# Kernel tuning notes

Measured on AMD Instinct MI355X. Metric: run time of the kernel, lower is better.

The kernel has to match this reference:

```python
"""Hybrid decoder block: parallel head groups (HGRN2 gated linear recurrence + Mamba-2 SSD)
sharing one combined input projection and one output projection, sandwich RMSNorm around
the mixer and around a dense SwiGLU FFN.

Inputs : x (BATCH, SEQ, D_MODEL) float32 plus per-layer parameters stacked on a leading DEPTH axis.
Output : (BATCH, SEQ, D_MODEL)
"""
import math
import jax, jax.numpy as jnp
from jax import lax

D_MODEL = 2048
BATCH = 2
SEQ = 8192
DEPTH = 1

HG_HEADS = 8
HG_DK = 128
HG_DV = 128
HG_KEY = HG_HEADS * HG_DK
HG_VAL = HG_HEADS * HG_DV
HG_CHUNK = 64
SSD_HEADS = 16
SSD_HEADDIM = 64
SSD_WIDTH = SSD_HEADS * SSD_HEADDIM
SSD_GROUPS = 2
SSD_HPG = SSD_HEADS // SSD_GROUPS
SSD_STATE = 128
SSD_CONV = 4
SSD_CHUNK = 128
SSD_CONV_DIM = SSD_WIDTH + 2 * SSD_GROUPS * SSD_STATE
D_MIX = HG_VAL + SSD_WIDTH
D_FF = ((8 * D_MODEL + 3 * 256 - 1) // (3 * 256)) * 256
NORM_EPS = 1e-6
IN_SPLITS = (HG_KEY, HG_KEY, HG_VAL, HG_VAL, SSD_WIDTH, SSD_CONV_DIM, SSD_HEADS)
N_IN = HG_KEY * 2 + HG_VAL * 2 + SSD_WIDTH + SSD_CONV_DIM + SSD_HEADS


def _split_points():
    pts, acc = [], 0
    for s in IN_SPLITS[:-1]:
        acc += s
        pts.append(acc)
    return pts


def rms_norm(x, w):
    xf = x.astype(jnp.float32)
    y = xf * lax.rsqrt(jnp.mean(xf * xf, axis=-1, keepdims=True) + NORM_EPS)
    return (y * w.astype(jnp.float32)).astype(x.dtype)


def group_rms_norm(x, w, n_groups):
    xf = x.astype(jnp.float32)
    shp = xf.shape
    xg = xf.reshape(shp[:-1] + (n_groups, shp[-1] // n_groups))
    xg = xg * lax.rsqrt(jnp.mean(xg * xg, axis=-1, keepdims=True) + NORM_EPS)
    return xg.reshape(shp) * w.astype(jnp.float32)


def hgrn2_mixer(q_raw, f_raw, i_in, g_in, lb, norm_w):
    """HGRN2: f = lb + (1-lb) sigmoid(.), S_t = diag(f_t) S_{t-1} + (1-f_t) i_t^T, o_t = S_t^T q_t.
    Chunkwise: exact pairwise intra-chunk decays, state carried across chunks by lax.scan."""
    bsz, seqlen, _ = q_raw.shape
    nc = seqlen // HG_CHUNK
    q = jax.nn.silu(q_raw.astype(jnp.float32)) * (HG_DK ** -0.5)
    forget = lb + (1.0 - lb) * jax.nn.sigmoid(f_raw.astype(jnp.float32))
    log_f = jnp.log(forget)
    k = 1.0 - forget
    v = i_in.astype(jnp.float32)

    def to_chunks(t, d):
        return t.reshape(bsz, nc, HG_CHUNK, HG_HEADS, d).transpose(1, 0, 3, 2, 4)

    causal = jnp.tril(jnp.ones((HG_CHUNK, HG_CHUNK), dtype=bool))

    def step(S, inp):
        qc, kc, vc, gc = inp
        b = jnp.cumsum(gc, axis=2)
        rel = jnp.where(causal[:, :, None], b[:, :, :, None, :] - b[:, :, None, :, :], -jnp.inf)
        scores = jnp.sum(qc[:, :, :, None, :] * kc[:, :, None, :, :] * jnp.exp(rel), axis=-1)
        o = (jnp.einsum('bhts,bhsv->bhtv', scores, vc)
             + jnp.einsum('bhtk,bhkv->bhtv', qc * jnp.exp(b), S))
        b_last = b[:, :, -1, :]
        S_new = (S * jnp.exp(b_last)[..., None]
                 + jnp.einsum('bhsk,bhsv->bhkv', kc * jnp.exp(b_last[:, :, None, :] - b), vc))
        return S_new, o

    S0 = jnp.zeros((bsz, HG_HEADS, HG_DK, HG_DV), jnp.float32)
    _, o = lax.scan(step, S0, (to_chunks(q, HG_DK), to_chunks(k, HG_DK),
                               to_chunks(v, HG_DV), to_chunks(log_f, HG_DK)))
    o = o.transpose(1, 0, 3, 2, 4).reshape(bsz, seqlen, HG_VAL)
    o = group_rms_norm(o, norm_w, HG_HEADS) * jax.nn.silu(g_in.astype(jnp.float32))
    return o.astype(q_raw.dtype)


def causal_depthwise_conv(u, w, b):
    ch = u.shape[-1]
    out = lax.conv_general_dilated(u, w[:, None, :].astype(u.dtype), window_strides=(1,),
                                   padding=[(SSD_CONV - 1, 0)],
                                   dimension_numbers=('NWC', 'WIO', 'NWC'),
                                   feature_group_count=ch)
    return out + b.astype(u.dtype)


def ssd_chunked(x, a, Bm, Cm):
    """Mamba-2 SSD with scalar per-head decay, chunked form.
    x (B,L,G,Hg,P) already multiplied by dt; a (B,L,G,Hg) = dt*A; Bm, Cm (B,L,G,N)."""
    bsz, seqlen = x.shape[:2]
    nc = seqlen // SSD_CHUNK
    x = x.reshape(bsz, nc, SSD_CHUNK, SSD_GROUPS, SSD_HPG, SSD_HEADDIM)
    a = a.reshape(bsz, nc, SSD_CHUNK, SSD_GROUPS, SSD_HPG)
    Bm = Bm.reshape(bsz, nc, SSD_CHUNK, SSD_GROUPS, SSD_STATE)
    Cm = Cm.reshape(bsz, nc, SSD_CHUNK, SSD_GROUPS, SSD_STATE)
    a_cs = jnp.cumsum(a, axis=2)
    tril = jnp.tril(jnp.ones((SSD_CHUNK, SSD_CHUNK), dtype=bool))
    seg = jnp.where(tril[:, :, None, None], a_cs[:, :, :, None] - a_cs[:, :, None, :], -jnp.inf)
    decay_in = jnp.exp(seg)
    cb = jnp.einsum('bctgn,bcsgn->bctsg', Cm, Bm)
    y_diag = jnp.einsum('bctsgh,bcsghp->bctghp', cb[..., None] * decay_in, x)
    decay_states = jnp.exp(a_cs[:, :, -1:] - a_cs)
    states = jnp.einsum('bcsgn,bcsghp->bcghpn', Bm, x * decay_states[..., None])
    states = jnp.concatenate([jnp.zeros_like(states[:, :1]), states], axis=1)
    chunk_tot = jnp.pad(a_cs[:, :, -1], ((0, 0), (1, 0), (0, 0), (0, 0)))
    cs2 = jnp.cumsum(chunk_tot, axis=1)
    trilc = jnp.tril(jnp.ones((nc + 1, nc + 1), dtype=bool))
    seg_c = jnp.where(trilc[:, :, None, None], cs2[:, :, None] - cs2[:, None, :], -jnp.inf)
    new_states = jnp.einsum('bzcgh,bcghpn->bzghpn', jnp.exp(seg_c), states)
    prev = new_states[:, :-1]
    y_off = jnp.einsum('bctgn,bcghpn->bctghp', Cm, prev) * jnp.exp(a_cs)[..., None]
    return (y_diag + y_off).reshape(bsz, seqlen, SSD_GROUPS, SSD_HPG, SSD_HEADDIM)


def ssd_mixer(z, xbc, dt_raw, conv_w, conv_b, dt_bias, a_log, d_skip, norm_w):
    bsz, seqlen, _ = z.shape
    xbc = jax.nn.silu(causal_depthwise_conv(xbc, conv_w, conv_b)).astype(jnp.float32)
    xs = xbc[..., :SSD_WIDTH].reshape(bsz, seqlen, SSD_GROUPS, SSD_HPG, SSD_HEADDIM)
    Bm = xbc[..., SSD_WIDTH:SSD_WIDTH + SSD_GROUPS * SSD_STATE].reshape(bsz, seqlen, SSD_GROUPS, SSD_STATE)
    Cm = xbc[..., SSD_WIDTH + SSD_GROUPS * SSD_STATE:].reshape(bsz, seqlen, SSD_GROUPS, SSD_STATE)
    dt = jax.nn.softplus(dt_raw.astype(jnp.float32) + dt_bias.astype(jnp.float32))
    dt = dt.reshape(bsz, seqlen, SSD_GROUPS, SSD_HPG)
    A = -jnp.exp(a_log.astype(jnp.float32)).reshape(SSD_GROUPS, SSD_HPG)
    y = ssd_chunked(xs * dt[..., None], dt * A, Bm, Cm)
    y = y + d_skip.astype(jnp.float32).reshape(SSD_GROUPS, SSD_HPG)[:, :, None] * xs
    y = y.reshape(bsz, seqlen, SSD_WIDTH)
    y = group_rms_norm(y * jax.nn.silu(z.astype(jnp.float32)), norm_w, SSD_GROUPS)
    return y.astype(z.dtype)


def setup_inputs(seed: int = 0) -> dict:
    key = jax.random.key(seed)
    ks = jax.random.split(key, 20)
    f32 = jnp.float32

    def nrm(k, shape, scale):
        return jax.random.normal(k, shape, f32) * scale

    x = nrm(ks[0], (BATCH, SEQ, D_MODEL), 1.0)
    pre_mix_norm_w = 1.0 + nrm(ks[1], (DEPTH, D_MODEL), 0.02)
    w_in = nrm(ks[2], (DEPTH, D_MODEL, N_IN), D_MODEL ** -0.5)
    lb_logits = nrm(ks[3], (DEPTH + 1, HG_KEY), 0.5)
    conv_w = nrm(ks[4], (DEPTH, SSD_CONV, SSD_CONV_DIM), SSD_CONV ** -0.5)
    conv_b = nrm(ks[5], (DEPTH, SSD_CONV_DIM), 0.02)
    dt0 = jnp.exp(jax.random.uniform(ks[6], (DEPTH, SSD_HEADS), f32, math.log(1e-3), math.log(1e-1)))
    dt_bias = dt0 + jnp.log(-jnp.expm1(-dt0))
    a_log = jnp.log(jax.random.uniform(ks[7], (DEPTH, SSD_HEADS), f32, 1.0, 16.0))
    d_skip = 1.0 + nrm(ks[8], (DEPTH, SSD_HEADS), 0.1)
    hgrn_norm_w = 1.0 + nrm(ks[9], (DEPTH, HG_VAL), 0.02)
    ssd_norm_w = 1.0 + nrm(ks[10], (DEPTH, SSD_WIDTH), 0.02)
    w_out = nrm(ks[11], (DEPTH, D_MIX, D_MODEL), D_MIX ** -0.5)
    post_mix_norm_w = 1.0 + nrm(ks[12], (DEPTH, D_MODEL), 0.02)
    pre_ffn_norm_w = 1.0 + nrm(ks[13], (DEPTH, D_MODEL), 0.02)
    w_gate = nrm(ks[14], (DEPTH, D_MODEL, D_FF), D_MODEL ** -0.5)
    w_up = nrm(ks[15], (DEPTH, D_MODEL, D_FF), D_MODEL ** -0.5)
    w_down = nrm(ks[16], (DEPTH, D_FF, D_MODEL), D_FF ** -0.5)
    post_ffn_norm_w = 1.0 + nrm(ks[17], (DEPTH, D_MODEL), 0.02)
    return {"x": x, "pre_mix_norm_w": pre_mix_norm_w, "w_in": w_in, "lb_logits": lb_logits,
            "conv_w": conv_w, "conv_b": conv_b, "dt_bias": dt_bias, "a_log": a_log,
            "d_skip": d_skip, "hgrn_norm_w": hgrn_norm_w, "ssd_norm_w": ssd_norm_w,
            "w_out": w_out, "post_mix_norm_w": post_mix_norm_w, "pre_ffn_norm_w": pre_ffn_norm_w,
            "w_gate": w_gate, "w_up": w_up, "w_down": w_down, "post_ffn_norm_w": post_ffn_norm_w}


def reference(x, pre_mix_norm_w, w_in, lb_logits, conv_w, conv_b, dt_bias, a_log, d_skip,
              hgrn_norm_w, ssd_norm_w, w_out, post_mix_norm_w, pre_ffn_norm_w,
              w_gate, w_up, w_down, post_ffn_norm_w):
    lb_all = jnp.cumsum(jax.nn.softmax(lb_logits.astype(jnp.float32), axis=0), axis=0)
    split_pts = _split_points()
    for l in range(DEPTH):
        h = rms_norm(x, pre_mix_norm_w[l])
        proj = jnp.einsum('bld,dn->bln', h, w_in[l])
        q_raw, f_raw, i_in, g_in, z, xbc, dt_raw = jnp.split(proj, split_pts, axis=-1)
        o_a = hgrn2_mixer(q_raw, f_raw, i_in, g_in, lb_all[l], hgrn_norm_w[l])
        o_b = ssd_mixer(z, xbc, dt_raw, conv_w[l], conv_b[l], dt_bias[l], a_log[l],
                        d_skip[l], ssd_norm_w[l])
        mix = jnp.einsum('blm,md->bld', jnp.concatenate([o_a, o_b], axis=-1), w_out[l])
        x = x + rms_norm(mix, post_mix_norm_w[l])
        h = rms_norm(x, pre_ffn_norm_w[l])
        hid = jax.nn.silu(jnp.einsum('bld,df->blf', h, w_gate[l])) * jnp.einsum('bld,df->blf', h, w_up[l])
        ff = jnp.einsum('blf,fd->bld', hid, w_down[l])
        x = x + rms_norm(ff, post_ffn_norm_w[l])
    return x
```

## Files before the change

kernel.hip:

```cpp
#include <hip/hip_runtime.h>
#include <hip/hip_cooperative_groups.h>
#include <cstdio>
#include <cstdint>
namespace cg = cooperative_groups;
namespace pg8 {
#define PG8_LAS __attribute__((address_space(3)))
typedef unsigned short bf16_t;
typedef short bf16x8 __attribute__((ext_vector_type(8)));
typedef float f32x4 __attribute__((ext_vector_type(4)));
typedef unsigned u32x4 __attribute__((ext_vector_type(4)));
constexpr int BM = 256, BK = 64, HALF = 128, HTB = HALF * BK * 2  , STAGE_BYTES = 8 * HTB, NXCD = 8, WGM = 8;

__host__ __device__ __forceinline__ int lds_byte(int r, int c) { const int st = (r >> 4) * 2 + (c >> 5), rr = r & 15, cc = c & 31, ob = rr * 64 + cc * 2; return st * 1024 + (ob ^ (((ob >> 9) & 1) << 5)); }
__host__ __device__ __forceinline__ void stage_rc(int b, int& R, int& C) { const int st = b / 1024, sb = b % 1024, swz = sb ^ (((sb >> 9) & 1) << 5); R = (st >> 1) * 16 + swz / 64; C = (st & 1) * 32 + (swz % 64) / 2; }
__host__ __device__ __forceinline__ int perm32(int rho) { const int n = rho >> 4, i = rho & 15; return 8 * (i >> 2) + 4 * n + (i & 3); }

struct Unit { int pm, pn; };
struct Gemm { const bf16_t* A; const bf16_t* Bt; int M, N, K; };

struct StaticOrder {
    int nM, nN, nwg, G, c;
    __host__ __device__ void init(int M, int N, int G_, int c_) { nM = M / BM; nN = N / BM; nwg = nM * nN; G = G_; c = c_; }
    __host__ __device__ bool next(int i, Unit& u) const {
        const long L = (long)i * G + c; if (L >= nwg) return false;
        int wgid = (int)L; { const int q = nwg / NXCD, r = nwg % NXCD, xcd = wgid % NXCD, off = wgid / NXCD; wgid = (xcd < r ? xcd * (q + 1) : r * (q + 1) + (xcd - r) * q) + off; }
        const int nig = WGM * nN, gid = wgid / nig, fm = gid * WGM, gsz = (nM - fm) < WGM ? (nM - fm) : WGM;
        u.pm = fm + ((wgid % nig) % gsz); u.pn = (wgid % nig) / gsz; return true;
    }
    __device__ __forceinline__ void a_ready(const Unit&) const {}
    __device__ __forceinline__ void done(const Unit&) const {}
};

__device__ __forceinline__ unsigned cvt_pk_bf16(float lo, float hi) { unsigned r; asm volatile("v_cvt_pk_bf16_f32 %0, %1, %2" : "=v"(r) : "v"(lo), "v"(hi)); return r; }
struct EpiBf16 {
    static constexpr bool PERM = true, AFTER_DRAIN = false;
    bf16_t* O; int ldc;
    __device__ __forceinline__ void operator()(const f32x4 (&acc)[2][2][4][2], const Unit& u, int wr, int wc, int fr, int fq) const {
        const int row0 = u.pm * BM + wr * 64 + fr; const int col0 = u.pn * BM + wc * 32 + 8 * fq;
#pragma unroll
        for (int ai = 0; ai < 2; ++ai)
#pragma unroll
            for (int m = 0; m < 4; ++m) { bf16_t* rowp = O + (size_t)(row0 + ai * HALF + m * 16) * ldc + col0;
#pragma unroll
                for (int bj = 0; bj < 2; ++bj) { const f32x4 v0 = acc[ai][bj][m][0], v1 = acc[ai][bj][m][1];
                    u32x4 w; w.x = cvt_pk_bf16(v0[0], v0[1]); w.y = cvt_pk_bf16(v0[2], v0[3]); w.z = cvt_pk_bf16(v1[0], v1[1]); w.w = cvt_pk_bf16(v1[2], v1[3]);
                    *(u32x4*)(rowp + bj * HALF) = w; } }
    }
};
__device__ __forceinline__ float silu_f(float v) { return v / (1.0f + __expf(-v)); }
struct EpiSwiglu {
    static constexpr bool PERM = true, AFTER_DRAIN = false;
    bf16_t* O; int ldc;
    __device__ __forceinline__ void operator()(const f32x4 (&acc)[2][2][4][2], const Unit& u, int wr, int wc, int fr, int fq) const {
        const int row0 = u.pm * BM + wr * 64 + fr; const int col0 = u.pn * HALF + wc * 32 + 8 * fq;
#pragma unroll
        for (int ai = 0; ai < 2; ++ai)
#pragma unroll
            for (int m = 0; m < 4; ++m) { bf16_t* rowp = O + (size_t)(row0 + ai * HALF + m * 16) * ldc + col0;
                const f32x4 g0 = acc[ai][0][m][0], g1 = acc[ai][0][m][1], u0 = acc[ai][1][m][0], u1 = acc[ai][1][m][1];
                u32x4 w; w.x = cvt_pk_bf16(silu_f(g0[0]) * u0[0], silu_f(g0[1]) * u0[1]); w.y = cvt_pk_bf16(silu_f(g0[2]) * u0[2], silu_f(g0[3]) * u0[3]);
                w.z = cvt_pk_bf16(silu_f(g1[0]) * u1[0], silu_f(g1[1]) * u1[1]); w.w = cvt_pk_bf16(silu_f(g1[2]) * u1[2], silu_f(g1[3]) * u1[3]);
                *(u32x4*)rowp = w; }
    }
};

template <class Epi, class Sched, bool ALIGN_EPI = false, bool SP2 = false>
__device__ __forceinline__ void gemm_phase(PG8_LAS unsigned char* lds, const Gemm g, const Sched& S, const Epi& E) {
    const int tid = threadIdx.x, wid = __builtin_amdgcn_readfirstlane(tid >> 6), lane = tid & 63, wr = wid >> 2, wc = wid & 3, fr = lane & 15, fq = lane >> 4;
    const int K = g.K, nt = K / BK;
    unsigned voffA[2], voffB[2];
#pragma unroll
    for (int i = 0; i < 2; ++i) { int R, C; stage_rc(tid * 16 + i * 8192, R, C); const int Rb = Epi::PERM ? ((R & ~31) + perm32(R & 31)) : R;
        voffA[i] = (unsigned)(R * K + C) * 2u; voffB[i] = (unsigned)(Rb * K + C) * 2u; }
    const size_t kstep = (size_t)(BK * 2);
    const size_t hstep = (size_t)HALF * K * 2;
    const size_t tstep = 2 * hstep;
    const unsigned ldsw = (unsigned)wid * 1024u;
    const int aoff = lds_byte(wr * 64 + fr, fq * 8), boff = lds_byte(wc * 32 + fr, fq * 8);
#define PG8_SA(b, h) (((b) * 2 + (h)) * HTB)
#define PG8_SB(b, h) ((4 + (b) * 2 + (h)) * HTB)
#define PG8_STAGE(bufoff, gbase, voff) do { _Pragma("unroll") for (int _i = 0; _i < 2; ++_i) \
        __builtin_amdgcn_global_load_lds((const unsigned*)((const char*)(gbase) + (voff)[_i]), (PG8_LAS unsigned*)(lds + (bufoff) + ldsw + _i * 8192), 16, 0, 0); } while (0)
#define PG8_LDA(dst, b, h) do { _Pragma("unroll") for (int m = 0; m < 4; ++m) _Pragma("unroll") for (int k = 0; k < 2; ++k) dst[m][k] = *(const PG8_LAS bf16x8*)(lds + PG8_SA(b, h) + aoff + m * 2048 + k * 1024); } while (0)
#define PG8_LDB(dst, b, h) do { _Pragma("unroll") for (int n = 0; n < 2; ++n) _Pragma("unroll") for (int k = 0; k < 2; ++k) dst[n][k] = *(const PG8_LAS bf16x8*)(lds + PG8_SB(b, h) + boff + n * 2048 + k * 1024); } while (0)
#define PG8_MMA(ai, bj, At, Bt) do { __builtin_amdgcn_s_setprio(1); _Pragma("unroll") for (int m = 0; m < 4; ++m) _Pragma("unroll") for (int n = 0; n < 2; ++n) _Pragma("unroll") for (int k = 0; k < 2; ++k) \
        acc[ai][bj][m][n] = __builtin_amdgcn_mfma_f32_16x16x32_bf16(Bt[n][k], At[m][k], acc[ai][bj][m][n], 0, 0, 0); __builtin_amdgcn_s_setprio(0); } while (0)
#define PG8_WAIT_V(n) asm volatile("s_waitcnt vmcnt(" #n ")" ::: "memory")
#define PG8_WAIT_L(n) asm volatile("s_waitcnt lgkmcnt(" #n ")" ::: "memory")
#define PG8_BAR __builtin_amdgcn_s_barrier()
#define PG8_SCHED __builtin_amdgcn_sched_barrier(0)
    Unit cur, nxt; int ui = 0;
    if (!S.next(0, cur)) return;
    f32x4 acc[2][2][4][2];
#pragma unroll
    for (int a = 0; a < 2; ++a)
#pragma unroll
        for (int b = 0; b < 2; ++b)
#pragma unroll
            for (int m = 0; m < 4; ++m)
#pragma unroll
                for (int n = 0; n < 2; ++n) acc[a][b][m][n] = (f32x4){0.f, 0.f, 0.f, 0.f};
    bf16x8 At[4][2], B0[2][2], B1[2][2];
    const char* cA = (const char*)g.A + (size_t)cur.pm * tstep; const char* cB = (const char*)g.Bt + (size_t)cur.pn * tstep;
    S.a_ready(cur);
    if constexpr (SP2) {
        PG8_STAGE(PG8_SB(0, 0), cB, voffB); PG8_STAGE(PG8_SB(0, 1), cB + hstep, voffB); PG8_STAGE(PG8_SA(0, 0), cA, voffA); PG8_STAGE(PG8_SA(0, 1), cA + hstep, voffA);
        if (wr == 1) PG8_BAR;
        PG8_WAIT_V(2); PG8_BAR;
        PG8_STAGE(PG8_SB(1, 0), cB + kstep, voffB); PG8_STAGE(PG8_SA(1, 0), cA + kstep, voffA); PG8_STAGE(PG8_SB(1, 1), cB + hstep + kstep, voffB);
        PG8_WAIT_V(6); PG8_BAR;
    } else {
        PG8_STAGE(PG8_SB(0, 0), cB, voffB); PG8_STAGE(PG8_SA(0, 0), cA, voffA); PG8_STAGE(PG8_SB(0, 1), cB + hstep, voffB); PG8_STAGE(PG8_SA(0, 1), cA + hstep, voffA);
        if (wr == 1) PG8_BAR;
        PG8_WAIT_V(4); PG8_BAR;
        PG8_STAGE(PG8_SB(1, 0), cB + kstep, voffB); PG8_STAGE(PG8_SA(1, 0), cA + kstep, voffA); PG8_STAGE(PG8_SB(1, 1), cB + hstep + kstep, voffB);
        PG8_WAIT_V(6); PG8_BAR;
    }
    for (;;) {
        const bool has_next = S.next(ui + 1, nxt);
        const char* nA = has_next ? (const char*)g.A + (size_t)nxt.pm * tstep : cA; const char* nB = has_next ? (const char*)g.Bt + (size_t)nxt.pn * tstep : cB;
        for (int t = 0; t < nt; t += 2) {
            const bool last = (t == nt - 2);
            const char* a1 = cA + (size_t)(t + 1) * kstep;
            const char* a2 = last ? nA : cA + (size_t)(t + 2) * kstep; const char* b2 = last ? nB : cB + (size_t)(t + 2) * kstep;
            const char* a3 = a2 + kstep; const char* b3 = b2 + kstep;
            if (last && has_next) S.a_ready(nxt);
            if constexpr (SP2) {
            PG8_LDB(B0, 0, 0); PG8_LDB(B1, 0, 1); PG8_SCHED; PG8_LDA(At, 0, 0); PG8_STAGE(PG8_SA(1, 1), a1 + hstep, voffA);
            PG8_WAIT_V(8); PG8_WAIT_L(0); PG8_BAR; PG8_MMA(0, 0, At, B0); PG8_MMA(0, 1, At, B1); PG8_BAR; PG8_SCHED;
            PG8_LDA(At, 0, 1); PG8_STAGE(PG8_SB(0, 0), b2, voffB); PG8_STAGE(PG8_SB(0, 1), b2 + hstep, voffB); PG8_STAGE(PG8_SA(0, 0), a2, voffA);
            PG8_WAIT_V(8); PG8_WAIT_L(0); PG8_BAR; PG8_MMA(1, 0, At, B0); PG8_MMA(1, 1, At, B1); PG8_BAR; PG8_SCHED;
            PG8_LDB(B0, 1, 0); PG8_LDB(B1, 1, 1); PG8_SCHED; PG8_LDA(At, 1, 0); PG8_STAGE(PG8_SA(0, 1), a2 + hstep, voffA);
            PG8_WAIT_V(8); PG8_WAIT_L(0); PG8_BAR; PG8_MMA(0, 0, At, B0); PG8_MMA(0, 1, At, B1); PG8_BAR; PG8_SCHED;
            PG8_LDA(At, 1, 1); PG8_STAGE(PG8_SB(1, 0), b3, voffB); PG8_STAGE(PG8_SB(1, 1), b3 + hstep, voffB); PG8_STAGE(PG8_SA(1, 0), a3, voffA);
            PG8_WAIT_V(8); PG8_WAIT_L(0); PG8_BAR; PG8_MMA(1, 0, At, B0); PG8_MMA(1, 1, At, B1); PG8_BAR; PG8_SCHED;
            } else {
            PG8_LDB(B0, 0, 0); PG8_SCHED; PG8_LDA(At, 0, 0); PG8_STAGE(PG8_SA(1, 1), a1 + hstep, voffA);
            PG8_WAIT_L(8); PG8_BAR; PG8_WAIT_L(0); PG8_MMA(0, 0, At, B0); PG8_BAR; PG8_SCHED;
            PG8_LDB(B1, 0, 1); PG8_STAGE(PG8_SB(0, 0), b2, voffB);
            PG8_BAR; PG8_WAIT_L(0); PG8_MMA(0, 1, At, B1); PG8_BAR;
            PG8_LDA(At, 0, 1); PG8_STAGE(PG8_SA(0, 0), a2, voffA);
            PG8_BAR; PG8_WAIT_L(0); PG8_MMA(1, 0, At, B0); PG8_BAR; PG8_SCHED;
            PG8_STAGE(PG8_SB(0, 1), b2 + hstep, voffB);
            PG8_WAIT_V(6); PG8_BAR; PG8_MMA(1, 1, At, B1); PG8_BAR;
            PG8_LDB(B0, 1, 0); PG8_SCHED; PG8_LDA(At, 1, 0); PG8_STAGE(PG8_SA(0, 1), a2 + hstep, voffA);
            PG8_WAIT_L(8); PG8_BAR; PG8_WAIT_L(0); PG8_MMA(0, 0, At, B0); PG8_BAR; PG8_SCHED;
            PG8_LDB(B1, 1, 1); PG8_STAGE(PG8_SB(1, 0), b3, voffB);
            PG8_BAR; PG8_WAIT_L(0); PG8_MMA(0, 1, At, B1); PG8_BAR;
            PG8_LDA(At, 1, 1); PG8_STAGE(PG8_SA(1, 0), a3, voffA);
            PG8_BAR; PG8_WAIT_L(0); PG8_MMA(1, 0, At, B0); PG8_BAR; PG8_SCHED;
            PG8_STAGE(PG8_SB(1, 1), b3 + hstep, voffB);
            PG8_WAIT_V(6); PG8_BAR; PG8_MMA(1, 1, At, B1); PG8_BAR;
            }
        }
        if constexpr (ALIGN_EPI) { if (wr == 0) PG8_BAR; }
        if constexpr (!Epi::AFTER_DRAIN) { E(acc, cur, wr, wc, fr, fq); S.done(cur); }
        if (!has_next) break;
#pragma unroll
        for (int a = 0; a < 2; ++a)
#pragma unroll
            for (int b = 0; b < 2; ++b)
#pragma unroll
                for (int m = 0; m < 4; ++m)
#pragma unroll
                    for (int n = 0; n < 2; ++n) acc[a][b][m][n] = (f32x4){0.f, 0.f, 0.f, 0.f};
        cur = nxt; cA = nA; cB = nB; ++ui;
        if constexpr (ALIGN_EPI) { if (wr == 1) PG8_BAR; }
    }
    PG8_WAIT_V(0);
    if constexpr (!ALIGN_EPI) { if (wr == 0) PG8_BAR; }
    PG8_BAR;
    if constexpr (Epi::AFTER_DRAIN) { E.fused(acc, cur, wr, wc, fr, fq, lds, wid, lane); S.done(cur); }
#undef PG8_SA
#undef PG8_SB
#undef PG8_STAGE
#undef PG8_LDA
#undef PG8_LDB
#undef PG8_MMA
#undef PG8_WAIT_V
#undef PG8_WAIT_L
#undef PG8_BAR
#undef PG8_SCHED
}
}

constexpr int BATCH = 2, SEQ = 8192, M = BATCH * SEQ, D = 2048;
constexpr int NIN = 6672, NINP = 6912, DFF = 5632, NGU = 2 * DFF;
constexpr int C_Q = 0, C_F = 1024, C_I = 2048, C_G = 3072, C_Z = 4096, C_XBC = 5120, C_DT = 6656;
constexpr int XBC_W = 1536;
constexpr float EPS = 1e-6f;
constexpr size_t MiB = 1u << 20;
constexpr size_t WS_CTL = 0, CTL_ZERO_BYTES = 65536;
constexpr size_t WS_WIN = 1 * MiB;
constexpr size_t WS_WOUT = 28 * MiB;
constexpr size_t WS_WGU = 36 * MiB;
constexpr size_t WS_WDN = 80 * MiB;
constexpr size_t WS_XN = 102 * MiB;
constexpr size_t WS_PROJ = 166 * MiB;
constexpr size_t WS_ST = 382 * MiB;
constexpr size_t WS_DEC = 478 * MiB;
constexpr size_t WS_END = 480 * MiB;
constexpr int LDS_BYTES = 147456;

#define LAS __attribute__((address_space(3)))
typedef unsigned short bf16;
typedef float f32x4 __attribute__((ext_vector_type(4)));
typedef unsigned u32x4 __attribute__((ext_vector_type(4)));
#define LDS_WAIT() asm volatile("s_waitcnt lgkmcnt(0)" ::: "memory")
__device__ __forceinline__ float bf2f(unsigned short u) { return __uint_as_float(((unsigned)u) << 16); }
__device__ __forceinline__ unsigned f2bf(float f) { unsigned u = __float_as_uint(f); return (u + 0x7fffu + ((u >> 16) & 1u)) >> 16; }
__device__ __forceinline__ unsigned pk2(float lo, float hi) { return f2bf(lo) | (f2bf(hi) << 16); }
__device__ __forceinline__ float bflo(unsigned w) { return __uint_as_float(w << 16); }
__device__ __forceinline__ float bfhi(unsigned w) { return __uint_as_float(w & 0xffff0000u); }
__device__ __forceinline__ float wave_sum(float v) {
#pragma unroll
    for (int o = 1; o < 64; o <<= 1) v += __shfl_xor(v, o);
    return v;
}
__device__ __forceinline__ float sigm(float x) { return 1.0f / (1.0f + __expf(-x)); }
__device__ __forceinline__ float silu(float x) { return x / (1.0f + __expf(-x)); }

struct Params {
    const float *x, *pre_mix_w, *w_in, *lb_logits, *conv_w, *conv_b, *dt_bias, *a_log, *d_skip, *hgrn_nw, *ssd_nw, *w_out, *post_mix_w, *pre_ffn_w, *w_gate, *w_up, *w_down, *post_ffn_w;
    float* out; unsigned char* ws;
};

__device__ __forceinline__ void transpose_item(const float* W, int K, int N, bf16* WT, int k0, int n0, int rowb, LAS float* scr, int lane) {
    const int n_in = n0 + (lane & 31);
#pragma unroll 8
    for (int i = 0; i < 32; ++i) { const int kk = 2 * i + (lane >> 5); scr[kk * 33 + (lane & 31)] = (n_in < N) ? W[(size_t)(k0 + kk) * N + n_in] : 0.f; }
    LDS_WAIT();
    const int c = lane & 7;
#pragma unroll
    for (int j = 0; j < 4; ++j) { const int n = (lane >> 3) + 8 * j; const LAS float* s = scr + (8 * c) * 33 + n;
        u32x4 o; o.x = pk2(s[0 * 33], s[1 * 33]); o.y = pk2(s[2 * 33], s[3 * 33]); o.z = pk2(s[4 * 33], s[5 * 33]); o.w = pk2(s[6 * 33], s[7 * 33]);
        *(u32x4*)(WT + (size_t)(rowb + n) * K + k0 + 8 * c) = o; }
    LDS_WAIT();
}
__device__ __forceinline__ void rms_row_to_bf16(const float* xrow, const float* w, bf16* orow, int lane) {
    f32x4 v[8]; float ss = 0.f;
#pragma unroll
    for (int j = 0; j < 4; ++j) { const int base = 8 * (lane + 64 * j); v[2 * j] = *(const f32x4*)(xrow + base); v[2 * j + 1] = *(const f32x4*)(xrow + base + 4);
        const f32x4 a = v[2 * j], b = v[2 * j + 1]; ss += (a.x * a.x + a.y * a.y) + (a.z * a.z + a.w * a.w) + (b.x * b.x + b.y * b.y) + (b.z * b.z + b.w * b.w); }
    const float r = rsqrtf(wave_sum(ss) * (1.0f / D) + EPS);
#pragma unroll
    for (int j = 0; j < 4; ++j) { const int base = 8 * (lane + 64 * j); const f32x4 w0 = *(const f32x4*)(w + base), w1 = *(const f32x4*)(w + base + 4); const f32x4 a = v[2 * j], b = v[2 * j + 1];
        u32x4 o; o.x = pk2(a.x * r * w0.x, a.y * r * w0.y); o.y = pk2(a.z * r * w0.z, a.w * r * w0.w); o.z = pk2(b.x * r * w1.x, b.y * r * w1.y); o.w = pk2(b.z * r * w1.z, b.w * r * w1.w);
        *(u32x4*)(orow + base) = o; }
}

#define XB_TMO      128
#define XB_XCNT(j)  (256  + 64 * (j))
#define XB_XSUB(j)  (1280 + 64 * (j))
#define XB_XGEN(j)  (2304 + 64 * (j))
#define XB_TOP      3328
#define XB_TOPGEN   3392
#define XCD_BAR_WORDS 3456
#define XB_SPIN_CAP (1u << 18)

__device__ __forceinline__ unsigned xb_ld(unsigned* p)              { return __hip_atomic_load(p, __ATOMIC_RELAXED, __HIP_MEMORY_SCOPE_AGENT); }
__device__ __forceinline__ unsigned xb_add(unsigned* p, unsigned v) { return __hip_atomic_fetch_add(p, v, __ATOMIC_RELAXED, __HIP_MEMORY_SCOPE_AGENT); }
__device__ __forceinline__ unsigned xb_xcc_id() { return (unsigned)__builtin_amdgcn_s_getreg((3 << 11) | 20) & 0xFu; }
#define XB_SPIN(cond, bar) do { unsigned _sp = 0; while (cond) { __builtin_amdgcn_s_sleep(1); \
    if ((++_sp & 255u) == 0u) { if (xb_ld(&(bar)[XB_TMO])) break; if (_sp > XB_SPIN_CAP) { atomicAdd(&(bar)[XB_TMO], 1u); break; } } } } while (0)

struct XcdBarrier {
    unsigned* bar; unsigned x;
    volatile LAS unsigned* st;
};

__device__ __forceinline__ XcdBarrier xcd_barrier_post(unsigned* bar, volatile LAS unsigned* st) {
    XcdBarrier b; b.bar = bar; b.x = xb_xcc_id(); b.st = st;
    if (threadIdx.x == 0) (void)xb_add(&bar[XB_XCNT(b.x)], 1u);
    return b;
}
__device__ __forceinline__ void xcd_barrier_complete(unsigned* bar, unsigned x, unsigned& nloc, unsigned& nx) {
    const unsigned G = gridDim.x * gridDim.y * gridDim.z;
    unsigned sum, cnt, mine, sp = 0u;
    for (;;) {
        sum = 0u; cnt = 0u; mine = 0u;
#pragma unroll
        for (unsigned j = 0; j < 16; ++j) { const unsigned c = xb_ld(&bar[XB_XCNT(j)]); sum += c; cnt += (c > 0u) ? 1u : 0u; mine = (j == x) ? c : mine; }
        if (sum == G) break;
        __builtin_amdgcn_s_sleep(1);
        if ((++sp & 255u) == 0u) { if (xb_ld(&bar[XB_TMO])) break; if (sp > XB_SPIN_CAP) { atomicAdd(&bar[XB_TMO], 1u); break; } }
    }
    nloc = mine > 0u ? mine : 1u; nx = cnt > 0u ? cnt : 1u;
}

__device__ __forceinline__ void xcd_barrier(const XcdBarrier& b) {
    asm volatile("s_waitcnt vmcnt(0)" ::: "memory");
    __syncthreads();
    if (threadIdx.x == 0) {
        unsigned* bar = b.bar;
        __builtin_amdgcn_s_waitcnt(0);
        unsigned nloc = b.st[0], nx = b.st[1];
        if (nloc == 0u) { xcd_barrier_complete(bar, b.x, nloc, nx); b.st[0] = nloc; b.st[1] = nx; }
        const unsigned old = xb_add(&bar[XB_XSUB(b.x)], 1u);
        const unsigned gen = old / nloc;
        if (old + 1u == (gen + 1u) * nloc) {
            __builtin_amdgcn_fence(__ATOMIC_RELEASE, "agent");
            asm volatile("s_waitcnt vmcnt(0)" ::: "memory");
            const unsigned og = xb_add(&bar[XB_TOP], 1u);
            const unsigned tg = og / nx;
            if (og + 1u == (tg + 1u) * nx) xb_add(&bar[XB_TOPGEN], 1u);
            else XB_SPIN(xb_ld(&bar[XB_TOPGEN]) == tg, bar);
            __builtin_amdgcn_fence(__ATOMIC_ACQUIRE, "agent");
            xb_add(&bar[XB_XGEN(b.x)], 1u);
            asm volatile("s_waitcnt vmcnt(0)" ::: "memory");
        } else {
            XB_SPIN(xb_ld(&bar[XB_XGEN(b.x)]) == gen, bar);
            __builtin_amdgcn_fence(__ATOMIC_ACQUIRE, "agent");
            asm volatile("s_waitcnt vmcnt(0)" ::: "memory");
        }
    }
    __syncthreads();
}
__device__ __forceinline__ void naive_hgrn(LAS unsigned char* lds, const Params& p, int bh) {
    const int tid = threadIdx.x, lane = tid & 63, wave = tid >> 6, quarter = tid >> 7, v = tid & 127;
    const int b = bh >> 3, h = bh & 7;
    const bf16* proj = (const bf16*)(p.ws + WS_PROJ); bf16* mixin = (bf16*)(p.ws + WS_XN);
    LAS float* fq = (LAS float*)lds; LAS float* qq = fq + 2048; LAS float* part = qq + 2048;
    float S[32];
#pragma unroll
    for (int i = 0; i < 32; ++i) S[i] = 0.f;
    for (int t0 = 0; t0 < SEQ; t0 += 16) {
        const size_t rowb = (size_t)b * SEQ + t0;
        for (int e = tid; e < 2048; e += 512) { const int tt = e >> 7, k = e & 127; const bf16* pr = proj + (rowb + tt) * NINP + h * 128 + k;
            const float qr = bf2f(pr[C_Q]), fr = bf2f(pr[C_F]); const float l0 = p.lb_logits[h * 128 + k], l1 = p.lb_logits[1024 + h * 128 + k]; const float lb = 1.0f / (1.0f + expf(l1 - l0));
            fq[e] = lb + (1.0f - lb) * sigm(fr); qq[e] = silu(qr) * 0.08838834764831845f; }
        __syncthreads();
        for (int tt = 0; tt < 16; ++tt) { const float iv = bf2f(proj[(rowb + tt) * NINP + C_I + h * 128 + v]); float acc = 0.f;
#pragma unroll
            for (int kk = 0; kk < 32; ++kk) { const float f = fq[tt * 128 + quarter * 32 + kk]; S[kk] = f * S[kk] + (1.0f - f) * iv; acc += S[kk] * qq[tt * 128 + quarter * 32 + kk]; }
            part[(quarter * 16 + tt) * 128 + v] = acc; }
        __syncthreads();
        for (int tt = 2 * wave; tt < 2 * wave + 2; ++tt) {
            float o0 = 0.f, o1 = 0.f;
#pragma unroll
            for (int q = 0; q < 4; ++q) { o0 += part[(q * 16 + tt) * 128 + lane]; o1 += part[(q * 16 + tt) * 128 + 64 + lane]; }
            const float r = rsqrtf(wave_sum(o0 * o0 + o1 * o1) * (1.0f / 128.0f) + EPS);
            const bf16* pr = proj + (rowb + tt) * NINP + C_G + h * 128; const float g0 = bf2f(pr[lane]), g1 = bf2f(pr[64 + lane]);
            bf16* mo = mixin + (rowb + tt) * 2048 + h * 128;
            mo[lane] = (bf16)f2bf(o0 * r * p.hgrn_nw[h * 128 + lane] * silu(g0)); mo[64 + lane] = (bf16)f2bf(o1 * r * p.hgrn_nw[h * 128 + 64 + lane] * silu(g1));
        }
        __syncthreads();
    }
}
__device__ __forceinline__ void naive_ssd(LAS unsigned char* lds, const Params& p, int bg) {
    const int tid = threadIdx.x, lane = tid & 63, wave = tid >> 6;
    const int b = bg >> 1, g = bg & 1, hh = wave, head = g * 8 + hh, pp = lane;
    const bf16* proj = (const bf16*)(p.ws + WS_PROJ); bf16* mixin = (bf16*)(p.ws + WS_XN);
    LAS float* Bs = (LAS float*)lds; LAS float* Cs = Bs + 2048; LAS float* xs = Cs + 2048; LAS float* yb = xs + 8192; LAS float* dtl = yb + 8192;
    float hst[128];
#pragma unroll
    for (int i = 0; i < 128; ++i) hst[i] = 0.f;
    const float A = -expf(p.a_log[head]), Dk = p.d_skip[head];
    for (int t0 = 0; t0 < SEQ; t0 += 16) {
        const size_t rowb = (size_t)b * SEQ + t0;
        for (int e = tid; e < 16 * 768; e += 512) { const int tt = e / 768, ch = e - tt * 768;
            const int col = ch < 512 ? g * 512 + ch : (ch < 640 ? 1024 + g * 128 + (ch - 512) : 1280 + g * 128 + (ch - 640));
            float acc = p.conv_b[col];
#pragma unroll
            for (int kk = 0; kk < 4; ++kk) { const int ts = t0 + tt - 3 + kk; if (ts >= 0) acc += p.conv_w[kk * XBC_W + col] * bf2f(proj[((size_t)b * SEQ + ts) * NINP + C_XBC + col]); }
            const float val = silu(acc);
            if (ch < 512) xs[tt * 512 + ch] = val; else if (ch < 640) Bs[tt * 128 + ch - 512] = val; else Cs[tt * 128 + ch - 640] = val; }
        if (tid < 128) { const int tt = tid >> 3, h8 = tid & 7; const float xr = bf2f(proj[(rowb + tt) * NINP + C_DT + g * 8 + h8]) + p.dt_bias[g * 8 + h8]; dtl[tid] = xr > 20.f ? xr : log1pf(expf(xr)); }
        __syncthreads();
        for (int tt = 0; tt < 16; ++tt) { const float dt = dtl[tt * 8 + hh], dA = expf(dt * A), xv = xs[tt * 512 + hh * 64 + pp], xdt = xv * dt; float y = 0.f;
#pragma unroll
            for (int n = 0; n < 128; ++n) { hst[n] = dA * hst[n] + xdt * Bs[tt * 128 + n]; y += Cs[tt * 128 + n] * hst[n]; }
            y += Dk * xv; const float z = bf2f(proj[(rowb + tt) * NINP + C_Z + head * 64 + pp]); yb[tt * 512 + hh * 64 + pp] = y * silu(z); }
        __syncthreads();
        for (int tt = 2 * wave; tt < 2 * wave + 2; ++tt) {
            float yv[8]; float ss = 0.f;
#pragma unroll
            for (int j = 0; j < 8; ++j) { yv[j] = yb[tt * 512 + lane + 64 * j]; ss += yv[j] * yv[j]; }
            const float r = rsqrtf(wave_sum(ss) * (1.0f / 512.0f) + EPS);
            bf16* mo = mixin + (rowb + tt) * 2048 + 1024 + g * 512;
#pragma unroll
            for (int j = 0; j < 8; ++j) mo[lane + 64 * j] = (bf16)f2bf(yv[j] * r * p.ssd_nw[g * 512 + lane + 64 * j]);
        }
        __syncthreads();
    }
}

constexpr size_t WS_ST_S = WS_ST + 64 * MiB;
constexpr size_t WS_DEC_S = WS_DEC + 1 * MiB;
typedef short bf16x8 __attribute__((ext_vector_type(8)));
typedef unsigned u32x2 __attribute__((ext_vector_type(2)));
__device__ __forceinline__ f32x4 mma_lds(const LAS bf16* A, int lda, const LAS bf16* Bt, int ldb, int K, f32x4 acc, int lane) {
    const int r = lane & 15, q = lane >> 4;
    for (int k0 = 0; k0 < K; k0 += 32) {
        const bf16x8 a = *(const LAS bf16x8*)(A + r * lda + k0 + 8 * q);
        const bf16x8 b = *(const LAS bf16x8*)(Bt + r * ldb + k0 + 8 * q);
        acc = __builtin_amdgcn_mfma_f32_16x16x32_bf16(a, b, acc, 0, 0, 0);
    }
    return acc;
}
__device__ __forceinline__ f32x4 mma_lds_glb(const LAS bf16* A, int lda, const bf16* Bt, int ldb, int K, f32x4 acc, int lane) {
    const int r = lane & 15, q = lane >> 4;
    for (int k0 = 0; k0 < K; k0 += 32) {
        const bf16x8 a = *(const LAS bf16x8*)(A + r * lda + k0 + 8 * q);
        const bf16x8 b = *(const bf16x8*)(Bt + (size_t)r * ldb + k0 + 8 * q);
        acc = __builtin_amdgcn_mfma_f32_16x16x32_bf16(a, b, acc, 0, 0, 0);
    }
    return acc;
}
__device__ __forceinline__ float softplus(float x) { return x > 20.f ? x : log1pf(expf(x)); }

template <bool OUT>
__device__ __forceinline__ void hgrn_unit(LAS unsigned char* lds, const Params& p, int u) {
    const int tid = threadIdx.x, lane = tid & 63, wave = tid >> 6, I = tid >> 7, k = tid & 127, r = lane & 15, q = lane >> 4;
    const int b = u >> 10, c = (u >> 3) & 127, h = u & 7;
    const size_t row0 = (size_t)b * SEQ + c * 64;
    const bf16* proj = (const bf16*)(p.ws + WS_PROJ);
    const int uh = (b * 8 + h) * 128 + c;
    bf16* ST = (bf16*)(p.ws + WS_ST) + (size_t)uh * 16384;
    LAS float* Tsum = (LAS float*)lds;
    LAS bf16* vT = (LAS bf16*)(lds + 2048);
    LAS bf16* KdT = (LAS bf16*)(lds + 20480);
    LAS bf16* Qt = (LAS bf16*)(lds + 20480);
    LAS bf16* Qb = Qt + 64 * 136;
    LAS bf16* KT = Qb + 64 * 136;
    LAS bf16* P = KT + 160 * 136;
    LAS float* red = (LAS float*)(P + 64 * 72);
    const float l0 = p.lb_logits[h * 128 + k], l1 = p.lb_logits[1024 + h * 128 + k]; const float lb = 1.0f / (1.0f + expf(l1 - l0));
    float bl[16], kk[16], qv[16];
    {
        const bf16* pr = proj + (row0 + 16 * I) * NINP + h * 128 + k; float run = 0.f;
#pragma unroll
        for (int j = 0; j < 16; ++j) { const float fr = bf2f(pr[(size_t)j * NINP + C_F]); const float fg = lb + (1.0f - lb) * sigm(fr); run += logf(fg); bl[j] = run; kk[j] = 1.0f - fg;
            if (OUT) { const float qr = bf2f(pr[(size_t)j * NINP + C_Q]); qv[j] = silu(qr) * 0.08838834764831845f; } else qv[j] = 0.f; }
        Tsum[I * 128 + k] = run;
        const bf16* pv = pr + C_I; unsigned w[8];
#pragma unroll
        for (int j2 = 0; j2 < 8; ++j2) w[j2] = (unsigned)pv[(size_t)(2 * j2) * NINP] | ((unsigned)pv[(size_t)(2 * j2 + 1) * NINP] << 16);
        LAS u32x4* dst = (LAS u32x4*)(vT + k * 72 + 16 * I); dst[0] = (u32x4){w[0], w[1], w[2], w[3]}; dst[1] = (u32x4){w[4], w[5], w[6], w[7]};
    }
    __syncthreads();
    const float T0 = Tsum[k], T1 = Tsum[128 + k], T2 = Tsum[256 + k], T3 = Tsum[384 + k];
    const float start = (I > 0 ? T0 : 0.f) + (I > 1 ? T1 : 0.f) + (I > 2 ? T2 : 0.f), btot = (T0 + T1) + (T2 + T3);
    if (!OUT) {
        unsigned w[8]; const float e0 = btot - start;
#pragma unroll
        for (int j2 = 0; j2 < 8; ++j2) w[j2] = pk2(kk[2 * j2] * __expf(e0 - bl[2 * j2]), kk[2 * j2 + 1] * __expf(e0 - bl[2 * j2 + 1]));
        LAS u32x4* dst = (LAS u32x4*)(KdT + k * 72 + 16 * I); dst[0] = (u32x4){w[0], w[1], w[2], w[3]}; dst[1] = (u32x4){w[4], w[5], w[6], w[7]};
        if (I == 0) ((float*)(p.ws + WS_DEC))[(size_t)uh * 128 + k] = __expf(btot);
        __syncthreads();
#pragma unroll
        for (int n = 0; n < 8; ++n) {
            const f32x4 acc = mma_lds(KdT + 16 * wave * 72, 72, vT + 16 * n * 72, 72, 64, (f32x4){0.f, 0.f, 0.f, 0.f}, lane);
            *(u32x2*)(ST + (16 * n + r) * 128 + 16 * wave + 4 * q) = (u32x2){pk2(acc[0], acc[1]), pk2(acc[2], acc[3])};
        }
        __syncthreads();
        return;
    }
    {
        const float es = __expf(start);
#pragma unroll
        for (int j = 0; j < 16; ++j) { const int t = 16 * I + j; const float e1 = qv[j] * __expf(bl[j]); Qt[t * 136 + k] = (bf16)f2bf(e1); Qb[t * 136 + k] = (bf16)f2bf(e1 * es); }
        float Dacc = 0.f;
#pragma unroll
        for (int I2 = 0; I2 < 4; ++I2) {
            if (I2 >= I) { const int pair = I2 * (I2 + 1) / 2 + I;
#pragma unroll
                for (int j = 0; j < 16; ++j) KT[(pair * 16 + j) * 136 + k] = (bf16)f2bf(kk[j] * __expf(Dacc - bl[j]));
                Dacc += (I2 == 0 ? T0 : I2 == 1 ? T1 : I2 == 2 ? T2 : T3); }
        }
    }
    __syncthreads();
    {
        const int I2 = wave >> 1;
#pragma unroll
        for (int jj = 0; jj < 2; ++jj) { const int J = 2 * (wave & 1) + jj; f32x4 sc = (f32x4){0.f, 0.f, 0.f, 0.f};
            if (J <= I2) { const int pair = I2 * (I2 + 1) / 2 + J; sc = mma_lds(Qt + 16 * I2 * 136, 136, KT + pair * 16 * 136, 136, 128, sc, lane);
                if (J == I2) {
#pragma unroll
                    for (int j = 0; j < 4; ++j) if (r > 4 * q + j) sc[j] = 0.f; } }
#pragma unroll
            for (int j = 0; j < 4; ++j) P[(16 * I2 + 4 * q + j) * 72 + 16 * J + r] = (bf16)f2bf(sc[j]); }
    }
    __syncthreads();
    {
        const int rt = wave >> 1; f32x4 o[4]; float ssq[4] = {0.f, 0.f, 0.f, 0.f};
#pragma unroll
        for (int c4 = 0; c4 < 4; ++c4) { const int n = 4 * (wave & 1) + c4;
            f32x4 acc = mma_lds(P + 16 * rt * 72, 72, vT + 16 * n * 72, 72, 64, (f32x4){0.f, 0.f, 0.f, 0.f}, lane);
            acc = mma_lds_glb(Qb + 16 * rt * 136, 136, ST + (size_t)(16 * n) * 128, 128, 128, acc, lane);
            o[c4] = acc;
#pragma unroll
            for (int j = 0; j < 4; ++j) ssq[j] += acc[j] * acc[j]; }
#pragma unroll
        for (int j = 0; j < 4; ++j) { float s = ssq[j]; s += __shfl_xor(s, 1); s += __shfl_xor(s, 2); s += __shfl_xor(s, 4); s += __shfl_xor(s, 8); if (r == 0) red[(16 * rt + 4 * q + j) * 2 + (wave & 1)] = s; }
        __syncthreads();
        bf16* mixin = (bf16*)(p.ws + WS_XN);
#pragma unroll
        for (int j = 0; j < 4; ++j) { const int t = 16 * rt + 4 * q + j; const float rs = rsqrtf((red[t * 2] + red[t * 2 + 1]) * (1.0f / 128.0f) + EPS);
#pragma unroll
            for (int c4 = 0; c4 < 4; ++c4) { const int v = 16 * (4 * (wave & 1) + c4) + r; const float gg = bf2f(proj[(row0 + t) * NINP + C_G + h * 128 + v]);
                mixin[(row0 + t) * 2048 + h * 128 + v] = (bf16)f2bf(o[c4][j] * rs * p.hgrn_nw[h * 128 + v] * silu(gg)); } }
    }
    __syncthreads();
}

template <bool OUT>
__device__ __forceinline__ void ssd_unit(LAS unsigned char* lds, const Params& p, int u) {
    const int tid = threadIdx.x, lane = tid & 63, wave = tid >> 6, r = lane & 15, q = lane >> 4;
    const int b = u >> 7, c = (u >> 1) & 63, g = u & 1;
    const size_t row0 = (size_t)b * SEQ + c * 128;
    const bf16* proj = (const bf16*)(p.ws + WS_PROJ); bf16* mixin = (bf16*)(p.ws + WS_XN);
    LAS float* acs = (LAS float*)lds;
    LAS float* dtl = acs + 1024;
    LAS bf16* Cn = (LAS bf16*)(lds + 8192);
    LAS bf16* Bn = Cn + 128 * 136;
    LAS bf16* xT = Bn + 128 * 136;
    LAS bf16* xsN = xT + 64 * 136;
    LAS float* red = (LAS float*)(xsN + 128 * 72);
    {
        const int head = g * 8 + wave; const float A = -expf(p.a_log[head]), db = p.dt_bias[head];
        const float d0 = softplus(bf2f(proj[(row0 + lane) * NINP + C_DT + head]) + db), d1 = softplus(bf2f(proj[(row0 + 64 + lane) * NINP + C_DT + head]) + db);
        float a0 = d0 * A, a1 = d1 * A;
#pragma unroll
        for (int o = 1; o < 64; o <<= 1) { const float t0 = __shfl_up(a0, o), t1 = __shfl_up(a1, o); if (lane >= o) { a0 += t0; a1 += t1; } }
        a1 += __shfl(a0, 63);
        acs[wave * 128 + lane] = a0; acs[wave * 128 + 64 + lane] = a1; dtl[wave * 128 + lane] = d0; dtl[wave * 128 + 64 + lane] = d1;
        if (!OUT && lane == 63) ((float*)(p.ws + WS_DEC_S))[(b * 16 + head) * 64 + c] = __expf(a1);
    }
    {
        const int ch = tid & 127, which = (tid >> 7) & 1, seg = tid >> 8;
        if (OUT || which == 0) {
            const int col = 1024 + which * 256 + g * 128 + ch, tb = 64 * seg;
            const bf16* pc = proj + row0 * NINP + C_XBC + col;
            const float w0 = p.conv_w[col], w1 = p.conv_w[XBC_W + col], w2 = p.conv_w[2 * XBC_W + col], w3 = p.conv_w[3 * XBC_W + col], bias = p.conv_b[col];
            const bool hal = (c * 128 + tb) > 0;
            float r0 = hal ? bf2f(pc[(long)(tb - 3) * NINP]) : 0.f, r1 = hal ? bf2f(pc[(long)(tb - 2) * NINP]) : 0.f, r2 = hal ? bf2f(pc[(long)(tb - 1) * NINP]) : 0.f;
            LAS bf16* dstn = (which == 0 ? Bn : Cn);
            const bf16* pcc = pc + (long)tb * NINP;
#pragma unroll 4
            for (int i = 0; i < 64; ++i, pcc += NINP) { const float r3 = bf2f(*pcc); const float val = silu(bias + w0 * r0 + w1 * r1 + w2 * r2 + w3 * r3); r0 = r1; r1 = r2; r2 = r3;
                if (OUT) dstn[(tb + i) * 136 + ch] = (bf16)f2bf(val); else Cn[ch * 136 + tb + i] = (bf16)f2bf(val); }
        }
    }
    __syncthreads();
    f32x4 cb[8];
    if (OUT) {
#pragma unroll
        for (int n8 = 0; n8 < 8; ++n8) cb[n8] = mma_lds(Cn + 16 * wave * 136, 136, Bn + 16 * n8 * 136, 136, 128, (f32x4){0.f, 0.f, 0.f, 0.f}, lane);
        __syncthreads();
    }
    float ssq[4] = {0.f, 0.f, 0.f, 0.f};
    for (int hh = 0; hh < 8; ++hh) {
        const int head = g * 8 + hh;
        {
            const int pp = tid & 63, seg = tid >> 6, col = g * 512 + hh * 64 + pp, tb = 16 * seg;
            const bf16* pc = proj + row0 * NINP + C_XBC + col;
            const float w0 = p.conv_w[col], w1 = p.conv_w[XBC_W + col], w2 = p.conv_w[2 * XBC_W + col], w3 = p.conv_w[3 * XBC_W + col], bias = p.conv_b[col];
            const bool hal = (c * 128 + tb) > 0;
            float r0 = hal ? bf2f(pc[(long)(tb - 3) * NINP]) : 0.f, r1 = hal ? bf2f(pc[(long)(tb - 2) * NINP]) : 0.f, r2 = hal ? bf2f(pc[(long)(tb - 1) * NINP]) : 0.f;
            const float alast = acs[hh * 128 + 127];
            unsigned w[8]; float prev = 0.f;
            const bf16* pcc = pc + (long)tb * NINP;
#pragma unroll
            for (int i = 0; i < 16; ++i, pcc += NINP) { const float r3 = bf2f(*pcc); const float val = silu(bias + w0 * r0 + w1 * r1 + w2 * r2 + w3 * r3); r0 = r1; r1 = r2; r2 = r3;
                const int s = tb + i; float xv = val * dtl[hh * 128 + s];
                if (OUT) xsN[s * 72 + pp] = (bf16)f2bf(val); else xv *= __expf(alast - acs[hh * 128 + s]);
                if (i & 1) w[i >> 1] = pk2(prev, xv); else prev = xv; }
            LAS u32x4* dst = (LAS u32x4*)(xT + pp * 136 + tb); dst[0] = (u32x4){w[0], w[1], w[2], w[3]}; dst[1] = (u32x4){w[4], w[5], w[6], w[7]};
        }
        if (OUT) {
            LAS bf16* W = Bn;
#pragma unroll
            for (int n8 = 0; n8 < 8; ++n8)
#pragma unroll
                for (int j = 0; j < 4; ++j) { const int t = 16 * wave + 4 * q + j, s = 16 * n8 + r;
                    const float val = (s <= t) ? cb[n8][j] * __expf(acs[hh * 128 + t] - acs[hh * 128 + s]) : 0.f; W[t * 136 + s] = (bf16)f2bf(val); }
        }
        __syncthreads();
        if (OUT) {
            const bf16* prevS = (const bf16*)(p.ws + WS_ST_S) + (size_t)((b * 16 + head) * 64 + c) * 8192; const float Dk = p.d_skip[head];
#pragma unroll 1
            for (int c4 = 0; c4 < 4; ++c4) {
                const f32x4 accd = mma_lds(Bn + 16 * wave * 136, 136, xT + 16 * c4 * 136, 136, 128, (f32x4){0.f, 0.f, 0.f, 0.f}, lane);
                const f32x4 acco = mma_lds_glb(Cn + 16 * wave * 136, 136, prevS + (size_t)(16 * c4) * 128, 128, 128, (f32x4){0.f, 0.f, 0.f, 0.f}, lane);
#pragma unroll
                for (int j = 0; j < 4; ++j) { const int t = 16 * wave + 4 * q + j, pcol = 16 * c4 + r;
                    float y = accd[j] + __expf(acs[hh * 128 + t]) * acco[j] + Dk * bf2f(xsN[t * 72 + pcol]);
                    const float z = bf2f(proj[(row0 + t) * NINP + C_Z + head * 64 + pcol]); y *= silu(z); ssq[j] += y * y;
                    mixin[(row0 + t) * 2048 + 1024 + g * 512 + hh * 64 + pcol] = (bf16)f2bf(y * p.ssd_nw[g * 512 + hh * 64 + pcol]); }
            }
        } else {
            bf16* Lst = (bf16*)(p.ws + WS_ST_S) + (size_t)((b * 16 + head) * 64 + c) * 8192;
#pragma unroll
            for (int c4 = 0; c4 < 4; ++c4) {
                const f32x4 acc = mma_lds(Cn + 16 * wave * 136, 136, xT + 16 * c4 * 136, 136, 128, (f32x4){0.f, 0.f, 0.f, 0.f}, lane);
                *(u32x2*)(Lst + (16 * c4 + r) * 128 + 16 * wave + 4 * q) = (u32x2){pk2(acc[0], acc[1]), pk2(acc[2], acc[3])};
            }
        }
        __syncthreads();
    }
    if (OUT) {
#pragma unroll
        for (int j = 0; j < 4; ++j) { float s = ssq[j]; s += __shfl_xor(s, 1); s += __shfl_xor(s, 2); s += __shfl_xor(s, 4); s += __shfl_xor(s, 8); if (r == 0) red[16 * wave + 4 * q + j] = rsqrtf(s * (1.0f / 512.0f) + EPS); }
        __syncthreads();
        for (int e = tid; e < 128 * 64; e += 512) { const int t = e >> 6, c8 = e & 63; const float rs = red[t];
            u32x4* ptr = (u32x4*)(mixin + (row0 + t) * 2048 + 1024 + g * 512 + 8 * c8); u32x4 w = *ptr;
            w.x = pk2(bflo(w.x) * rs, bfhi(w.x) * rs); w.y = pk2(bflo(w.y) * rs, bfhi(w.y) * rs); w.z = pk2(bflo(w.z) * rs, bfhi(w.z) * rs); w.w = pk2(bflo(w.w) * rs, bfhi(w.w) * rs); *ptr = w; }
        __syncthreads();
    }
}

__device__ __forceinline__ void state_scan(const Params& p, int gt, int GT) {
    for (int e = gt; e < 131072; e += GT) {
        if (e < 65536) {
            const int bh = e >> 12, off4 = e & 4095;
            bf16* st = (bf16*)(p.ws + WS_ST) + (size_t)bh * 128 * 16384 + off4 * 4; const float* dec = (const float*)(p.ws + WS_DEC) + (size_t)bh * 128 * 128 + (off4 & 31) * 4;
            f32x4 S = (f32x4){0.f, 0.f, 0.f, 0.f};
            for (int c0 = 0; c0 < 128; c0 += 8) {
                u32x2 L[8]; f32x4 d[8];
#pragma unroll
                for (int i = 0; i < 8; ++i) { L[i] = *(const u32x2*)(st + (size_t)(c0 + i) * 16384); d[i] = *(const f32x4*)(dec + (c0 + i) * 128); }
#pragma unroll
                for (int i = 0; i < 8; ++i) { *(u32x2*)(st + (size_t)(c0 + i) * 16384) = (u32x2){pk2(S.x, S.y), pk2(S.z, S.w)};
                    S.x = d[i].x * S.x + bflo(L[i].x); S.y = d[i].y * S.y + bfhi(L[i].x); S.z = d[i].z * S.z + bflo(L[i].y); S.w = d[i].w * S.w + bfhi(L[i].y); }
            }
        } else {
            const int e2 = e - 65536, bhd = e2 >> 11, off4 = e2 & 2047;
            bf16* st = (bf16*)(p.ws + WS_ST_S) + (size_t)bhd * 64 * 8192 + off4 * 4; const float* dec = (const float*)(p.ws + WS_DEC_S) + bhd * 64;
            f32x4 S = (f32x4){0.f, 0.f, 0.f, 0.f};
            for (int c0 = 0; c0 < 64; c0 += 8) {
                u32x2 L[8]; float d[8];
#pragma unroll
                for (int i = 0; i < 8; ++i) { L[i] = *(const u32x2*)(st + (size_t)(c0 + i) * 8192); d[i] = dec[c0 + i]; }
#pragma unroll
                for (int i = 0; i < 8; ++i) { *(u32x2*)(st + (size_t)(c0 + i) * 8192) = (u32x2){pk2(S.x, S.y), pk2(S.z, S.w)};
                    S.x = d[i] * S.x + bflo(L[i].x); S.y = d[i] * S.y + bfhi(L[i].x); S.z = d[i] * S.z + bflo(L[i].y); S.w = d[i] * S.w + bfhi(L[i].y); }
            }
        }
    }
}

#ifndef MIX_MODE
#define MIX_MODE 1
#endif
__global__ void __launch_bounds__(512) fwd_kernel(Params p) {
    extern __shared__ __attribute__((aligned(16))) unsigned char lds_raw[];
    LAS unsigned char* lds = (LAS unsigned char*)lds_raw;
    cg::grid_group grid = cg::this_grid();
    volatile LAS unsigned* bst = (volatile LAS unsigned*)(lds + LDS_BYTES - 64);
    if (threadIdx.x < 2) bst[threadIdx.x] = 0u;
    __syncthreads();
    const XcdBarrier xbar = xcd_barrier_post((unsigned*)(p.ws + WS_CTL), bst);
#define GSYNC() xcd_barrier(xbar)
    const int tid = threadIdx.x, lane = tid & 63, wave = __builtin_amdgcn_readfirstlane(tid >> 6);
    const int G = gridDim.x, gw = blockIdx.x * 8 + wave, NGW = G * 8;
    bf16* WIN = (bf16*)(p.ws + WS_WIN); bf16* WOUT = (bf16*)(p.ws + WS_WOUT); bf16* WGU = (bf16*)(p.ws + WS_WGU); bf16* WDN = (bf16*)(p.ws + WS_WDN);
    bf16* XN = (bf16*)(p.ws + WS_XN); bf16* PROJ = (bf16*)(p.ws + WS_PROJ); bf16* HID = (bf16*)(p.ws + WS_PROJ); bf16* MIXO = (bf16*)(p.ws + WS_ST); bf16* FF = (bf16*)(p.ws + WS_ST);

    {
        LAS float* scr = (LAS float*)(lds + wave * 16384);
        constexpr int I_IN = 32 * (NINP / 32), I_OUT = 32 * (D / 32), I_G = 32 * (DFF / 32), I_DN = (DFF / 64) * (D / 32);
        constexpr int NITEMS = I_IN + I_OUT + 2 * I_G + I_DN;
        for (int it = gw; it < NITEMS; it += NGW) {
            int r = it;
            if (r < I_IN) { const int nb = NINP / 32, kb = r / nb, n0 = 32 * (r % nb); transpose_item(p.w_in, D, NIN, WIN, 64 * kb, n0, n0, scr, lane); continue; } r -= I_IN;
            if (r < I_OUT) { const int nb = D / 32, kb = r / nb, n0 = 32 * (r % nb); transpose_item(p.w_out, D, D, WOUT, 64 * kb, n0, n0, scr, lane); continue; } r -= I_OUT;
            if (r < I_G) { const int nb = DFF / 32, kb = r / nb, n0 = 32 * (r % nb); transpose_item(p.w_gate, D, DFF, WGU, 64 * kb, n0, 256 * (n0 >> 7) + (n0 & 127), scr, lane); continue; } r -= I_G;
            if (r < I_G) { const int nb = DFF / 32, kb = r / nb, n0 = 32 * (r % nb); transpose_item(p.w_up, D, DFF, WGU, 64 * kb, n0, 256 * (n0 >> 7) + 128 + (n0 & 127), scr, lane); continue; } r -= I_G;
            { const int nb = D / 32, kb = r / nb, n0 = 32 * (r % nb); transpose_item(p.w_down, DFF, D, WDN, 64 * kb, n0, n0, scr, lane); }
        }
        for (int m = gw; m < M; m += NGW) rms_row_to_bf16(p.x + (size_t)m * D, p.pre_mix_w, XN + (size_t)m * D, lane);
    }
    grid.sync();
    {
        pg8::Gemm g{XN, WIN, M, NINP, D}; pg8::StaticOrder S; S.init(M, NINP, G, (int)blockIdx.x); pg8::EpiBf16 E{PROJ, NINP};
        pg8::gemm_phase<pg8::EpiBf16, pg8::StaticOrder, true, true>(lds, g, S, E);
    }
    GSYNC();
    if (MIX_MODE != 0) {
        if (MIX_MODE != 3) for (int u = blockIdx.x; u < 256; u += G) ssd_unit<false>(lds, p, u);
        if (MIX_MODE != 2) for (int u = blockIdx.x; u < 2048; u += G) hgrn_unit<false>(lds, p, u);
        GSYNC();
        state_scan(p, (int)blockIdx.x * 512 + tid, G * 512);
        GSYNC();
        if (MIX_MODE != 3) for (int u = blockIdx.x; u < 256; u += G) ssd_unit<true>(lds, p, u);
        if (MIX_MODE != 2) for (int u = blockIdx.x; u < 2048; u += G) hgrn_unit<true>(lds, p, u);
    }
    if (MIX_MODE == 0 || MIX_MODE == 3) { if (blockIdx.x < 16) naive_hgrn(lds, p, (int)blockIdx.x); }
    if (MIX_MODE == 0 || MIX_MODE == 2) { if (blockIdx.x >= 16 && blockIdx.x < 20) naive_ssd(lds, p, (int)blockIdx.x - 16); }
    GSYNC();
    {
        pg8::Gemm g{XN, WOUT, M, D, D}; pg8::StaticOrder S; S.init(M, D, G, (int)blockIdx.x); pg8::EpiBf16 E{MIXO, D};
        pg8::gemm_phase<pg8::EpiBf16, pg8::StaticOrder, true, true>(lds, g, S, E);
    }
    GSYNC();
    for (int m = gw; m < M; m += NGW) {
        const float* xr = p.x + (size_t)m * D; const bf16* mr = MIXO + (size_t)m * D; float* orow = p.out + (size_t)m * D; bf16* xn = XN + (size_t)m * D;
        u32x4 mw[4]; float ss = 0.f;
#pragma unroll
        for (int j = 0; j < 4; ++j) { mw[j] = *(const u32x4*)(mr + 8 * (lane + 64 * j));
            const float a0 = bflo(mw[j].x), a1 = bfhi(mw[j].x), a2 = bflo(mw[j].y), a3 = bfhi(mw[j].y), a4 = bflo(mw[j].z), a5 = bfhi(mw[j].z), a6 = bflo(mw[j].w), a7 = bfhi(mw[j].w);
            ss += (a0 * a0 + a1 * a1) + (a2 * a2 + a3 * a3) + (a4 * a4 + a5 * a5) + (a6 * a6 + a7 * a7); }
        const float r1 = rsqrtf(wave_sum(ss) * (1.0f / D) + EPS);
        f32x4 x1[8]; float ss1 = 0.f;
#pragma unroll
        for (int j = 0; j < 4; ++j) { const int base = 8 * (lane + 64 * j);
            const f32x4 xa = *(const f32x4*)(xr + base), xb = *(const f32x4*)(xr + base + 4), wa = *(const f32x4*)(p.post_mix_w + base), wb = *(const f32x4*)(p.post_mix_w + base + 4);
            f32x4 a, b2;
            a.x = xa.x + bflo(mw[j].x) * r1 * wa.x; a.y = xa.y + bfhi(mw[j].x) * r1 * wa.y; a.z = xa.z + bflo(mw[j].y) * r1 * wa.z; a.w = xa.w + bfhi(mw[j].y) * r1 * wa.w;
            b2.x = xb.x + bflo(mw[j].z) * r1 * wb.x; b2.y = xb.y + bfhi(mw[j].z) * r1 * wb.y; b2.z = xb.z + bflo(mw[j].w) * r1 * wb.z; b2.w = xb.w + bfhi(mw[j].w) * r1 * wb.w;
            x1[2 * j] = a; x1[2 * j + 1] = b2; *(f32x4*)(orow + base) = a; *(f32x4*)(orow + base + 4) = b2;
            ss1 += (a.x * a.x + a.y * a.y) + (a.z * a.z + a.w * a.w) + (b2.x * b2.x + b2.y * b2.y) + (b2.z * b2.z + b2.w * b2.w); }
        const float r2 = rsqrtf(wave_sum(ss1) * (1.0f / D) + EPS);
#pragma unroll
        for (int j = 0; j < 4; ++j) { const int base = 8 * (lane + 64 * j); const f32x4 w0 = *(const f32x4*)(p.pre_ffn_w + base), w1 = *(const f32x4*)(p.pre_ffn_w + base + 4); const f32x4 a = x1[2 * j], b2 = x1[2 * j + 1];
            u32x4 o; o.x = pk2(a.x * r2 * w0.x, a.y * r2 * w0.y); o.y = pk2(a.z * r2 * w0.z, a.w * r2 * w0.w); o.z = pk2(b2.x * r2 * w1.x, b2.y * r2 * w1.y); o.w = pk2(b2.z * r2 * w1.z, b2.w * r2 * w1.w);
            *(u32x4*)(xn + base) = o; }
    }
    GSYNC();
    {
        pg8::Gemm g{XN, WGU, M, NGU, D}; pg8::StaticOrder S; S.init(M, NGU, G, (int)blockIdx.x); pg8::EpiSwiglu E{HID, DFF};
        pg8::gemm_phase<pg8::EpiSwiglu, pg8::StaticOrder, true, true>(lds, g, S, E);
    }
    GSYNC();
    {
        pg8::Gemm g{HID, WDN, M, D, DFF}; pg8::StaticOrder S; S.init(M, D, G, (int)blockIdx.x); pg8::EpiBf16 E{FF, D};
        pg8::gemm_phase<pg8::EpiBf16, pg8::StaticOrder, true, true>(lds, g, S, E);
    }
    GSYNC();
    for (int m = gw; m < M; m += NGW) {
        const bf16* fr = FF + (size_t)m * D; float* orow = p.out + (size_t)m * D;
        u32x4 mw[4]; float ss = 0.f;
#pragma unroll
        for (int j = 0; j < 4; ++j) { mw[j] = *(const u32x4*)(fr + 8 * (lane + 64 * j));
            const float a0 = bflo(mw[j].x), a1 = bfhi(mw[j].x), a2 = bflo(mw[j].y), a3 = bfhi(mw[j].y), a4 = bflo(mw[j].z), a5 = bfhi(mw[j].z), a6 = bflo(mw[j].w), a7 = bfhi(mw[j].w);
            ss += (a0 * a0 + a1 * a1) + (a2 * a2 + a3 * a3) + (a4 * a4 + a5 * a5) + (a6 * a6 + a7 * a7); }
        const float r1 = rsqrtf(wave_sum(ss) * (1.0f / D) + EPS);
#pragma unroll
        for (int j = 0; j < 4; ++j) { const int base = 8 * (lane + 64 * j);
            const f32x4 xa = *(const f32x4*)(orow + base), xb = *(const f32x4*)(orow + base + 4), wa = *(const f32x4*)(p.post_ffn_w + base), wb = *(const f32x4*)(p.post_ffn_w + base + 4);
            f32x4 a, b2;
            a.x = xa.x + bflo(mw[j].x) * r1 * wa.x; a.y = xa.y + bfhi(mw[j].x) * r1 * wa.y; a.z = xa.z + bflo(mw[j].y) * r1 * wa.z; a.w = xa.w + bfhi(mw[j].y) * r1 * wa.w;
            b2.x = xb.x + bflo(mw[j].z) * r1 * wb.x; b2.y = xb.y + bfhi(mw[j].z) * r1 * wb.y; b2.z = xb.z + bflo(mw[j].w) * r1 * wb.z; b2.w = xb.w + bfhi(mw[j].w) * r1 * wb.w;
            *(f32x4*)(orow + base) = a; *(f32x4*)(orow + base + 4) = b2; }
    }
}

extern "C" void kernel_launch(void* const* d_in, const int* in_sizes, int n_in, void* d_out, int out_size, void* d_ws, size_t ws_size, hipStream_t stream) {
    static int grid = 0;
    if (grid == 0) {
        if (n_in != 18 || in_sizes[0] != M * D || out_size != M * D || ws_size < WS_END) { fprintf(stderr, "kernel_launch: unexpected shapes (n_in %d, in0 %d, out %d, ws %zu)\n", n_in, n_in > 0 ? in_sizes[0] : -1, out_size, ws_size); grid = -1; return; }
        int dev = 0, cus = 0, per_cu = 0;
        if (hipGetDevice(&dev) != hipSuccess || hipDeviceGetAttribute(&cus, hipDeviceAttributeMultiprocessorCount, dev) != hipSuccess) { grid = -1; return; }
        if (hipFuncSetAttribute((const void*)fwd_kernel, hipFuncAttributeMaxDynamicSharedMemorySize, LDS_BYTES) != hipSuccess) { fprintf(stderr, "kernel_launch: hipFuncSetAttribute failed\n"); grid = -1; return; }
        if (hipOccupancyMaxActiveBlocksPerMultiprocessor(&per_cu, (const void*)fwd_kernel, 512, LDS_BYTES) != hipSuccess || per_cu < 1) { fprintf(stderr, "kernel_launch: occupancy query says %d\n", per_cu); per_cu = 1; }
        (void)hipGetLastError();
        grid = cus;
    }
    if (grid < 0) return;
    Params p{};
    p.x = (const float*)d_in[0]; p.pre_mix_w = (const float*)d_in[1]; p.w_in = (const float*)d_in[2]; p.lb_logits = (const float*)d_in[3]; p.conv_w = (const float*)d_in[4]; p.conv_b = (const float*)d_in[5];
    p.dt_bias = (const float*)d_in[6]; p.a_log = (const float*)d_in[7]; p.d_skip = (const float*)d_in[8]; p.hgrn_nw = (const float*)d_in[9]; p.ssd_nw = (const float*)d_in[10]; p.w_out = (const float*)d_in[11];
    p.post_mix_w = (const float*)d_in[12]; p.pre_ffn_w = (const float*)d_in[13]; p.w_gate = (const float*)d_in[14]; p.w_up = (const float*)d_in[15]; p.w_down = (const float*)d_in[16]; p.post_ffn_w = (const float*)d_in[17];
    p.out = (float*)d_out; p.ws = (unsigned char*)d_ws;
    if (hipMemsetAsync(d_ws, 0, CTL_ZERO_BYTES, stream) != hipSuccess) { fprintf(stderr, "kernel_launch: memset failed\n"); return; }
    void* args[] = {&p};
    hipError_t e = hipLaunchCooperativeKernel((const void*)fwd_kernel, dim3(grid), dim3(512), args, LDS_BYTES, stream);
    if (e != hipSuccess) fprintf(stderr, "kernel_launch: cooperative launch failed: %s (grid %d)\n", hipGetErrorString(e), grid);
}
```

Baseline: 2.155 ms.

## Fuse projection activations into GEMM epilogue and stage mixer states through LDS

Adds a per-column-block epilogue to the input projection GEMM that applies silu/scale to q, log-forget-gate to f, silu to g and z, and softplus(dt+bias) to dt, so the mixer units read activated values. The HGRN and SSD output units now prefetch the previous chunk state and gate/z values into registers and stage the state in LDS rather than reading it from global memory inside the MFMA loop. It also replaces __syncthreads with lighter barrier macros, uses 32-bit offsets, removes the naive fallback paths, and adds repetition macros for profiling. The extra transcendentals in the epilogue and the added register pressure are the main costs.

```diff
diff --git a/kernel.hip b/kernel.hip
--- a/kernel.hip
+++ b/kernel.hip
@@ -19,11 +19,11 @@
 struct Gemm { const bf16_t* A; const bf16_t* Bt; int M, N, K; };
 
 struct StaticOrder {
-    int nM, nN, nwg, G, c;
-    __host__ __device__ void init(int M, int N, int G_, int c_) { nM = M / BM; nN = N / BM; nwg = nM * nN; G = G_; c = c_; }
+    int nM, nN, nwg, G, c, reps;
+    __host__ __device__ void init(int M, int N, int G_, int c_, int reps_ = 1) { nM = M / BM; nN = N / BM; nwg = nM * nN; G = G_; c = c_; reps = reps_; }
     __host__ __device__ bool next(int i, Unit& u) const {
-        const long L = (long)i * G + c; if (L >= nwg) return false;
-        int wgid = (int)L; { const int q = nwg / NXCD, r = nwg % NXCD, xcd = wgid % NXCD, off = wgid / NXCD; wgid = (xcd < r ? xcd * (q + 1) : r * (q + 1) + (xcd - r) * q) + off; }
+        const long L = (long)i * G + c; if (L >= (long)nwg * reps) return false;
+        int wgid = (int)(L % nwg); { const int q = nwg / NXCD, r = nwg % NXCD, xcd = wgid % NXCD, off = wgid / NXCD; wgid = (xcd < r ? xcd * (q + 1) : r * (q + 1) + (xcd - r) * q) + off; }
         const int nig = WGM * nN, gid = wgid / nig, fm = gid * WGM, gsz = (nM - fm) < WGM ? (nM - fm) : WGM;
         u.pm = fm + ((wgid % nig) % gsz); u.pn = (wgid % nig) / gsz; return true;
     }
@@ -64,9 +64,47 @@
     }
 };
 
+struct EpiProj {
+    static constexpr bool PERM = true, AFTER_DRAIN = false;
+    bf16_t* O; int ldc; const float* lbv; const float* dtb;
+    template <int MODE> __device__ __forceinline__ static float tf(float v, float a) {
+        if (MODE == 1) return silu_f(v) * 0.08838834764831845f;
+        if (MODE == 2) return __logf(a + (1.0f - a) * __builtin_amdgcn_rcpf(1.0f + __expf(-v)));
+        if (MODE == 3) return silu_f(v);
+        if (MODE == 4) { const float x = v + a; return x > 20.f ? x : __logf(1.0f + __expf(x)); }
+        return v;
+    }
+    template <int MODE> __device__ __forceinline__ void run(const f32x4 (&acc)[2][2][4][2], const Unit& u, int wr, int wc, int fr, int fq) const {
+        const int row0 = u.pm * BM + wr * 64 + fr; const int col0 = u.pn * BM + wc * 32 + 8 * fq;
+#pragma unroll
+        for (int bj = 0; bj < 2; ++bj) {
+            f32x4 a0 = (f32x4){0.f, 0.f, 0.f, 0.f}, a1 = (f32x4){0.f, 0.f, 0.f, 0.f};
+            if (MODE == 2) { a0 = *(const f32x4*)(lbv + col0 + bj * HALF - 1024); a1 = *(const f32x4*)(lbv + col0 + bj * HALF - 1024 + 4); }
+            if (MODE == 4) { if (col0 + bj * HALF < 6672) { a0 = *(const f32x4*)(dtb + col0 + bj * HALF - 6656); a1 = *(const f32x4*)(dtb + col0 + bj * HALF - 6656 + 4); } }
+#pragma unroll
+            for (int ai = 0; ai < 2; ++ai)
+#pragma unroll
+                for (int m = 0; m < 4; ++m) { bf16_t* rowp = O + (size_t)(row0 + ai * HALF + m * 16) * ldc + col0 + bj * HALF;
+                    const f32x4 v0 = acc[ai][bj][m][0], v1 = acc[ai][bj][m][1];
+                    u32x4 w; w.x = cvt_pk_bf16(tf<MODE>(v0[0], a0[0]), tf<MODE>(v0[1], a0[1])); w.y = cvt_pk_bf16(tf<MODE>(v0[2], a0[2]), tf<MODE>(v0[3], a0[3]));
+                    w.z = cvt_pk_bf16(tf<MODE>(v1[0], a1[0]), tf<MODE>(v1[1], a1[1])); w.w = cvt_pk_bf16(tf<MODE>(v1[2], a1[2]), tf<MODE>(v1[3], a1[3]));
+                    *(u32x4*)rowp = w; }
+        }
+    }
+    __device__ __forceinline__ void operator()(const f32x4 (&acc)[2][2][4][2], const Unit& u, int wr, int wc, int fr, int fq) const {
+        const int pn = u.pn;
+        if (pn < 4) run<1>(acc, u, wr, wc, fr, fq);
+        else if (pn < 8) run<2>(acc, u, wr, wc, fr, fq);
+        else if (pn >= 12 && pn < 20) run<3>(acc, u, wr, wc, fr, fq);
+        else if (pn == 26) run<4>(acc, u, wr, wc, fr, fq);
+        else run<0>(acc, u, wr, wc, fr, fq);
+    }
+};
+
 template <class Epi, class Sched, bool ALIGN_EPI = false, bool SP2 = false>
 __device__ __forceinline__ void gemm_phase(PG8_LAS unsigned char* lds, const Gemm g, const Sched& S, const Epi& E) {
-    const int tid = threadIdx.x, wid = __builtin_amdgcn_readfirstlane(tid >> 6), lane = tid & 63, wr = wid >> 2, wc = wid & 3, fr = lane & 15, fq = lane >> 4;
+    int tid_ = threadIdx.x; asm volatile("" : "+v"(tid_));
+    const int tid = tid_, wid = __builtin_amdgcn_readfirstlane(tid >> 6), lane = tid & 63, wr = wid >> 2, wc = wid & 3, fr = lane & 15, fq = lane >> 4;
     const int K = g.K, nt = K / BK;
     unsigned voffA[2], voffB[2];
 #pragma unroll
@@ -191,6 +229,7 @@
 constexpr float EPS = 1e-6f;
 constexpr size_t MiB = 1u << 20;
 constexpr size_t WS_CTL = 0, CTL_ZERO_BYTES = 65536;
+constexpr size_t WS_LB = 65536;
 constexpr size_t WS_WIN = 1 * MiB;
 constexpr size_t WS_WOUT = 28 * MiB;
 constexpr size_t WS_WGU = 36 * MiB;
@@ -316,79 +355,13 @@
     }
     __syncthreads();
 }
-__device__ __forceinline__ void naive_hgrn(LAS unsigned char* lds, const Params& p, int bh) {
-    const int tid = threadIdx.x, lane = tid & 63, wave = tid >> 6, quarter = tid >> 7, v = tid & 127;
-    const int b = bh >> 3, h = bh & 7;
-    const bf16* proj = (const bf16*)(p.ws + WS_PROJ); bf16* mixin = (bf16*)(p.ws + WS_XN);
-    LAS float* fq = (LAS float*)lds; LAS float* qq = fq + 2048; LAS float* part = qq + 2048;
-    float S[32];
-#pragma unroll
-    for (int i = 0; i < 32; ++i) S[i] = 0.f;
-    for (int t0 = 0; t0 < SEQ; t0 += 16) {
-        const size_t rowb = (size_t)b * SEQ + t0;
-        for (int e = tid; e < 2048; e += 512) { const int tt = e >> 7, k = e & 127; const bf16* pr = proj + (rowb + tt) * NINP + h * 128 + k;
-            const float qr = bf2f(pr[C_Q]), fr = bf2f(pr[C_F]); const float l0 = p.lb_logits[h * 128 + k], l1 = p.lb_logits[1024 + h * 128 + k]; const float lb = 1.0f / (1.0f + expf(l1 - l0));
-            fq[e] = lb + (1.0f - lb) * sigm(fr); qq[e] = silu(qr) * 0.08838834764831845f; }
-        __syncthreads();
-        for (int tt = 0; tt < 16; ++tt) { const float iv = bf2f(proj[(rowb + tt) * NINP + C_I + h * 128 + v]); float acc = 0.f;
-#pragma unroll
-            for (int kk = 0; kk < 32; ++kk) { const float f = fq[tt * 128 + quarter * 32 + kk]; S[kk] = f * S[kk] + (1.0f - f) * iv; acc += S[kk] * qq[tt * 128 + quarter * 32 + kk]; }
-            part[(quarter * 16 + tt) * 128 + v] = acc; }
-        __syncthreads();
-        for (int tt = 2 * wave; tt < 2 * wave + 2; ++tt) {
-            float o0 = 0.f, o1 = 0.f;
-#pragma unroll
-            for (int q = 0; q < 4; ++q) { o0 += part[(q * 16 + tt) * 128 + lane]; o1 += part[(q * 16 + tt) * 128 + 64 + lane]; }
-            const float r = rsqrtf(wave_sum(o0 * o0 + o1 * o1) * (1.0f / 128.0f) + EPS);
-            const bf16* pr = proj + (rowb + tt) * NINP + C_G + h * 128; const float g0 = bf2f(pr[lane]), g1 = bf2f(pr[64 + lane]);
-            bf16* mo = mixin + (rowb + tt) * 2048 + h * 128;
-            mo[lane] = (bf16)f2bf(o0 * r * p.hgrn_nw[h * 128 + lane] * silu(g0)); mo[64 + lane] = (bf16)f2bf(o1 * r * p.hgrn_nw[h * 128 + 64 + lane] * silu(g1));
-        }
-        __syncthreads();
-    }
-}
-__device__ __forceinline__ void naive_ssd(LAS unsigned char* lds, const Params& p, int bg) {
-    const int tid = threadIdx.x, lane = tid & 63, wave = tid >> 6;
-    const int b = bg >> 1, g = bg & 1, hh = wave, head = g * 8 + hh, pp = lane;
-    const bf16* proj = (const bf16*)(p.ws + WS_PROJ); bf16* mixin = (bf16*)(p.ws + WS_XN);
-    LAS float* Bs = (LAS float*)lds; LAS float* Cs = Bs + 2048; LAS float* xs = Cs + 2048; LAS float* yb = xs + 8192; LAS float* dtl = yb + 8192;
-    float hst[128];
-#pragma unroll
-    for (int i = 0; i < 128; ++i) hst[i] = 0.f;
-    const float A = -expf(p.a_log[head]), Dk = p.d_skip[head];
-    for (int t0 = 0; t0 < SEQ; t0 += 16) {
-        const size_t rowb = (size_t)b * SEQ + t0;
-        for (int e = tid; e < 16 * 768; e += 512) { const int tt = e / 768, ch = e - tt * 768;
-            const int col = ch < 512 ? g * 512 + ch : (ch < 640 ? 1024 + g * 128 + (ch - 512) : 1280 + g * 128 + (ch - 640));
-            float acc = p.conv_b[col];
-#pragma unroll
-            for (int kk = 0; kk < 4; ++kk) { const int ts = t0 + tt - 3 + kk; if (ts >= 0) acc += p.conv_w[kk * XBC_W + col] * bf2f(proj[((size_t)b * SEQ + ts) * NINP + C_XBC + col]); }
-            const float val = silu(acc);
-            if (ch < 512) xs[tt * 512 + ch] = val; else if (ch < 640) Bs[tt * 128 + ch - 512] = val; else Cs[tt * 128 + ch - 640] = val; }
-        if (tid < 128) { const int tt = tid >> 3, h8 = tid & 7; const float xr = bf2f(proj[(rowb + tt) * NINP + C_DT + g * 8 + h8]) + p.dt_bias[g * 8 + h8]; dtl[tid] = xr > 20.f ? xr : log1pf(expf(xr)); }
-        __syncthreads();
-        for (int tt = 0; tt < 16; ++tt) { const float dt = dtl[tt * 8 + hh], dA = expf(dt * A), xv = xs[tt * 512 + hh * 64 + pp], xdt = xv * dt; float y = 0.f;
-#pragma unroll
-            for (int n = 0; n < 128; ++n) { hst[n] = dA * hst[n] + xdt * Bs[tt * 128 + n]; y += Cs[tt * 128 + n] * hst[n]; }
-            y += Dk * xv; const float z = bf2f(proj[(rowb + tt) * NINP + C_Z + head * 64 + pp]); yb[tt * 512 + hh * 64 + pp] = y * silu(z); }
-        __syncthreads();
-        for (int tt = 2 * wave; tt < 2 * wave + 2; ++tt) {
-            float yv[8]; float ss = 0.f;
-#pragma unroll
-            for (int j = 0; j < 8; ++j) { yv[j] = yb[tt * 512 + lane + 64 * j]; ss += yv[j] * yv[j]; }
-            const float r = rsqrtf(wave_sum(ss) * (1.0f / 512.0f) + EPS);
-            bf16* mo = mixin + (rowb + tt) * 2048 + 1024 + g * 512;
-#pragma unroll
-            for (int j = 0; j < 8; ++j) mo[lane + 64 * j] = (bf16)f2bf(yv[j] * r * p.ssd_nw[g * 512 + lane + 64 * j]);
-        }
-        __syncthreads();
-    }
-}
-
 constexpr size_t WS_ST_S = WS_ST + 64 * MiB;
 constexpr size_t WS_DEC_S = WS_DEC + 1 * MiB;
 typedef short bf16x8 __attribute__((ext_vector_type(8)));
 typedef unsigned u32x2 __attribute__((ext_vector_type(2)));
+#define LBAR() do { asm volatile("s_waitcnt lgkmcnt(0)" ::: "memory"); __builtin_amdgcn_s_barrier(); asm volatile("" ::: "memory"); } while (0)
+#define G16(base, eoff) (*(const u32x4*)((const bf16*)(base) + (unsigned)(eoff)))
+#define G2(base, eoff) (((const bf16*)(base))[(unsigned)(eoff)])
 __device__ __forceinline__ f32x4 mma_lds(const LAS bf16* A, int lda, const LAS bf16* Bt, int ldb, int K, f32x4 acc, int lane) {
     const int r = lane & 15, q = lane >> 4;
     for (int k0 = 0; k0 < K; k0 += 32) {
@@ -398,25 +371,15 @@
     }
     return acc;
 }
-__device__ __forceinline__ f32x4 mma_lds_glb(const LAS bf16* A, int lda, const bf16* Bt, int ldb, int K, f32x4 acc, int lane) {
-    const int r = lane & 15, q = lane >> 4;
-    for (int k0 = 0; k0 < K; k0 += 32) {
-        const bf16x8 a = *(const LAS bf16x8*)(A + r * lda + k0 + 8 * q);
-        const bf16x8 b = *(const bf16x8*)(Bt + (size_t)r * ldb + k0 + 8 * q);
-        acc = __builtin_amdgcn_mfma_f32_16x16x32_bf16(a, b, acc, 0, 0, 0);
-    }
-    return acc;
-}
-__device__ __forceinline__ float softplus(float x) { return x > 20.f ? x : log1pf(expf(x)); }
 
 template <bool OUT>
 __device__ __forceinline__ void hgrn_unit(LAS unsigned char* lds, const Params& p, int u) {
-    const int tid = threadIdx.x, lane = tid & 63, wave = tid >> 6, I = tid >> 7, k = tid & 127, r = lane & 15, q = lane >> 4;
+    const int tid = threadIdx.x, lane = tid & 63, wave = __builtin_amdgcn_readfirstlane(tid >> 6), I = wave >> 1, k = tid & 127, r = lane & 15, q = lane >> 4;
     const int b = u >> 10, c = (u >> 3) & 127, h = u & 7;
-    const size_t row0 = (size_t)b * SEQ + c * 64;
+    const unsigned row0 = (unsigned)(b * SEQ + c * 64), rowb = row0 * NINP;
     const bf16* proj = (const bf16*)(p.ws + WS_PROJ);
     const int uh = (b * 8 + h) * 128 + c;
-    bf16* ST = (bf16*)(p.ws + WS_ST) + (size_t)uh * 16384;
+    bf16* STb = (bf16*)(p.ws + WS_ST); const unsigned so = (unsigned)uh * 16384u;
     LAS float* Tsum = (LAS float*)lds;
     LAS bf16* vT = (LAS bf16*)(lds + 2048);
     LAS bf16* KdT = (LAS bf16*)(lds + 20480);
@@ -425,20 +388,32 @@
     LAS bf16* KT = Qb + 64 * 136;
     LAS bf16* P = KT + 160 * 136;
     LAS float* red = (LAS float*)(P + 64 * 72);
-    const float l0 = p.lb_logits[h * 128 + k], l1 = p.lb_logits[1024 + h * 128 + k]; const float lb = 1.0f / (1.0f + expf(l1 - l0));
+    LAS bf16* Sl = (LAS bf16*)(lds + 108544);
+    const int rt = wave >> 1;
+    u32x4 Sreg[4]; unsigned short greg[16];
+    if (OUT) {
+#pragma unroll
+        for (int i = 0; i < 4; ++i) { const int e = tid + 512 * i; Sreg[i] = G16(STb, so + (e >> 4) * 128 + 8 * (e & 15)); }
+#pragma unroll
+        for (int j = 0; j < 4; ++j)
+#pragma unroll
+            for (int c4 = 0; c4 < 4; ++c4) greg[j * 4 + c4] = G2(proj, rowb + (16 * rt + 4 * q + j) * NINP + C_G + h * 128 + 16 * (4 * (wave & 1) + c4) + r);
+    }
     float bl[16], kk[16], qv[16];
     {
-        const bf16* pr = proj + (row0 + 16 * I) * NINP + h * 128 + k; float run = 0.f;
-#pragma unroll
-        for (int j = 0; j < 16; ++j) { const float fr = bf2f(pr[(size_t)j * NINP + C_F]); const float fg = lb + (1.0f - lb) * sigm(fr); run += logf(fg); bl[j] = run; kk[j] = 1.0f - fg;
-            if (OUT) { const float qr = bf2f(pr[(size_t)j * NINP + C_Q]); qv[j] = silu(qr) * 0.08838834764831845f; } else qv[j] = 0.f; }
+        const unsigned po = rowb + 16 * I * NINP + h * 128 + k; float run = 0.f;
+        unsigned short fraw[16], qraw[16];
+#pragma unroll
+        for (int j = 0; j < 16; ++j) { fraw[j] = G2(proj, po + j * NINP + C_F); qraw[j] = OUT ? G2(proj, po + j * NINP + C_Q) : (unsigned short)0; }
+        unsigned w[8];
+#pragma unroll
+        for (int j2 = 0; j2 < 8; ++j2) w[j2] = (unsigned)G2(proj, po + C_I + (2 * j2) * NINP) | ((unsigned)G2(proj, po + C_I + (2 * j2 + 1) * NINP) << 16);
+#pragma unroll
+        for (int j = 0; j < 16; ++j) { const float gl = bf2f(fraw[j]); run += gl; bl[j] = run; kk[j] = 1.0f - __expf(gl); qv[j] = bf2f(qraw[j]); }
         Tsum[I * 128 + k] = run;
-        const bf16* pv = pr + C_I; unsigned w[8];
-#pragma unroll
-        for (int j2 = 0; j2 < 8; ++j2) w[j2] = (unsigned)pv[(size_t)(2 * j2) * NINP] | ((unsigned)pv[(size_t)(2 * j2 + 1) * NINP] << 16);
         LAS u32x4* dst = (LAS u32x4*)(vT + k * 72 + 16 * I); dst[0] = (u32x4){w[0], w[1], w[2], w[3]}; dst[1] = (u32x4){w[4], w[5], w[6], w[7]};
     }
-    __syncthreads();
+    LBAR();
     const float T0 = Tsum[k], T1 = Tsum[128 + k], T2 = Tsum[256 + k], T3 = Tsum[384 + k];
     const float start = (I > 0 ? T0 : 0.f) + (I > 1 ? T1 : 0.f) + (I > 2 ? T2 : 0.f), btot = (T0 + T1) + (T2 + T3);
     if (!OUT) {
@@ -447,13 +422,13 @@
         for (int j2 = 0; j2 < 8; ++j2) w[j2] = pk2(kk[2 * j2] * __expf(e0 - bl[2 * j2]), kk[2 * j2 + 1] * __expf(e0 - bl[2 * j2 + 1]));
         LAS u32x4* dst = (LAS u32x4*)(KdT + k * 72 + 16 * I); dst[0] = (u32x4){w[0], w[1], w[2], w[3]}; dst[1] = (u32x4){w[4], w[5], w[6], w[7]};
         if (I == 0) ((float*)(p.ws + WS_DEC))[(size_t)uh * 128 + k] = __expf(btot);
-        __syncthreads();
+        LBAR();
 #pragma unroll
         for (int n = 0; n < 8; ++n) {
             const f32x4 acc = mma_lds(KdT + 16 * wave * 72, 72, vT + 16 * n * 72, 72, 64, (f32x4){0.f, 0.f, 0.f, 0.f}, lane);
-            *(u32x2*)(ST + (16 * n + r) * 128 + 16 * wave + 4 * q) = (u32x2){pk2(acc[0], acc[1]), pk2(acc[2], acc[3])};
-        }
-        __syncthreads();
+            *(u32x2*)(STb + (unsigned)(so + (16 * n + r) * 128 + 16 * wave + 4 * q)) = (u32x2){pk2(acc[0], acc[1]), pk2(acc[2], acc[3])};
+        }
+        LBAR();
         return;
     }
     {
@@ -468,8 +443,10 @@
                 for (int j = 0; j < 16; ++j) KT[(pair * 16 + j) * 136 + k] = (bf16)f2bf(kk[j] * __expf(Dacc - bl[j]));
                 Dacc += (I2 == 0 ? T0 : I2 == 1 ? T1 : I2 == 2 ? T2 : T3); }
         }
-    }
-    __syncthreads();
+#pragma unroll
+        for (int i = 0; i < 4; ++i) { const int e = tid + 512 * i; *(LAS u32x4*)(Sl + (e >> 4) * 136 + 8 * (e & 15)) = Sreg[i]; }
+    }
+    LBAR();
     {
         const int I2 = wave >> 1;
 #pragma unroll
@@ -481,34 +458,35 @@
 #pragma unroll
             for (int j = 0; j < 4; ++j) P[(16 * I2 + 4 * q + j) * 72 + 16 * J + r] = (bf16)f2bf(sc[j]); }
     }
-    __syncthreads();
+    LBAR();
     {
-        const int rt = wave >> 1; f32x4 o[4]; float ssq[4] = {0.f, 0.f, 0.f, 0.f};
+        f32x4 o[4]; float ssq[4] = {0.f, 0.f, 0.f, 0.f};
 #pragma unroll
         for (int c4 = 0; c4 < 4; ++c4) { const int n = 4 * (wave & 1) + c4;
             f32x4 acc = mma_lds(P + 16 * rt * 72, 72, vT + 16 * n * 72, 72, 64, (f32x4){0.f, 0.f, 0.f, 0.f}, lane);
-            acc = mma_lds_glb(Qb + 16 * rt * 136, 136, ST + (size_t)(16 * n) * 128, 128, 128, acc, lane);
+            acc = mma_lds(Qb + 16 * rt * 136, 136, Sl + 16 * n * 136, 136, 128, acc, lane);
             o[c4] = acc;
 #pragma unroll
             for (int j = 0; j < 4; ++j) ssq[j] += acc[j] * acc[j]; }
 #pragma unroll
         for (int j = 0; j < 4; ++j) { float s = ssq[j]; s += __shfl_xor(s, 1); s += __shfl_xor(s, 2); s += __shfl_xor(s, 4); s += __shfl_xor(s, 8); if (r == 0) red[(16 * rt + 4 * q + j) * 2 + (wave & 1)] = s; }
-        __syncthreads();
+        LBAR();
         bf16* mixin = (bf16*)(p.ws + WS_XN);
 #pragma unroll
         for (int j = 0; j < 4; ++j) { const int t = 16 * rt + 4 * q + j; const float rs = rsqrtf((red[t * 2] + red[t * 2 + 1]) * (1.0f / 128.0f) + EPS);
 #pragma unroll
-            for (int c4 = 0; c4 < 4; ++c4) { const int v = 16 * (4 * (wave & 1) + c4) + r; const float gg = bf2f(proj[(row0 + t) * NINP + C_G + h * 128 + v]);
-                mixin[(row0 + t) * 2048 + h * 128 + v] = (bf16)f2bf(o[c4][j] * rs * p.hgrn_nw[h * 128 + v] * silu(gg)); } }
-    }
-    __syncthreads();
+            for (int c4 = 0; c4 < 4; ++c4) { const int v = 16 * (4 * (wave & 1) + c4) + r;
+                mixin[(unsigned)((row0 + t) * 2048 + h * 128 + v)] = (bf16)f2bf(o[c4][j] * rs * p.hgrn_nw[h * 128 + v] * bf2f(greg[j * 4 + c4])); } }
+    }
+    LBAR();
 }
 
 template <bool OUT>
 __device__ __forceinline__ void ssd_unit(LAS unsigned char* lds, const Params& p, int u) {
-    const int tid = threadIdx.x, lane = tid & 63, wave = tid >> 6, r = lane & 15, q = lane >> 4;
+    const int tid = threadIdx.x, lane = tid & 63, wave = __builtin_amdgcn_readfirstlane(tid >> 6), r = lane & 15, q = lane >> 4;
     const int b = u >> 7, c = (u >> 1) & 63, g = u & 1;
-    const size_t row0 = (size_t)b * SEQ + c * 128;
+    const unsigned row0 = (unsigned)(b * SEQ + c * 128), rowb = row0 * NINP;
+    const bool first = (c == 0);
     const bf16* proj = (const bf16*)(p.ws + WS_PROJ); bf16* mixin = (bf16*)(p.ws + WS_XN);
     LAS float* acs = (LAS float*)lds;
     LAS float* dtl = acs + 1024;
@@ -517,96 +495,135 @@
     LAS bf16* xT = Bn + 128 * 136;
     LAS bf16* xsN = xT + 64 * 136;
     LAS float* red = (LAS float*)(xsN + 128 * 72);
+    LAS bf16* PV = (LAS bf16*)(lds + 114176);
+    LAS bf16* hal = PV + 64 * 136;
+    const int headw = g * 8 + wave;
+    const float d0 = bf2f(G2(proj, rowb + lane * NINP + C_DT + headw)), d1 = bf2f(G2(proj, rowb + (64 + lane) * NINP + C_DT + headw));
+    u32x4 braw[OUT ? 8 : 4];
+#pragma unroll
+    for (int i = 0; i < (OUT ? 8 : 4); ++i) { const int e = tid + 512 * i, which = e >> 11, e2 = e & 2047;
+        braw[i] = G16(proj, rowb + (e2 >> 4) * NINP + C_XBC + 1024 + which * 256 + g * 128 + 8 * (e2 & 15)); }
+    const int cch = tid & 127, cwhich = (tid >> 7) & 1, cseg = tid >> 8, ccol = 1024 + cwhich * 256 + g * 128 + cch;
+    const bool cact = OUT || cwhich == 0;
+    float r0 = 0.f, r1 = 0.f, r2 = 0.f;
+    if (cact && cseg == 0 && !first) { const unsigned o = rowb + C_XBC + ccol; r0 = bf2f(G2(proj, o - 3 * NINP)); r1 = bf2f(G2(proj, o - 2 * NINP)); r2 = bf2f(G2(proj, o - NINP)); }
     {
-        const int head = g * 8 + wave; const float A = -expf(p.a_log[head]), db = p.dt_bias[head];
-        const float d0 = softplus(bf2f(proj[(row0 + lane) * NINP + C_DT + head]) + db), d1 = softplus(bf2f(proj[(row0 + 64 + lane) * NINP + C_DT + head]) + db);
+        const float A = -expf(p.a_log[headw]);
         float a0 = d0 * A, a1 = d1 * A;
 #pragma unroll
         for (int o = 1; o < 64; o <<= 1) { const float t0 = __shfl_up(a0, o), t1 = __shfl_up(a1, o); if (lane >= o) { a0 += t0; a1 += t1; } }
         a1 += __shfl(a0, 63);
         acs[wave * 128 + lane] = a0; acs[wave * 128 + 64 + lane] = a1; dtl[wave * 128 + lane] = d0; dtl[wave * 128 + 64 + lane] = d1;
-        if (!OUT && lane == 63) ((float*)(p.ws + WS_DEC_S))[(b * 16 + head) * 64 + c] = __expf(a1);
-    }
-    {
-        const int ch = tid & 127, which = (tid >> 7) & 1, seg = tid >> 8;
-        if (OUT || which == 0) {
-            const int col = 1024 + which * 256 + g * 128 + ch, tb = 64 * seg;
-            const bf16* pc = proj + row0 * NINP + C_XBC + col;
-            const float w0 = p.conv_w[col], w1 = p.conv_w[XBC_W + col], w2 = p.conv_w[2 * XBC_W + col], w3 = p.conv_w[3 * XBC_W + col], bias = p.conv_b[col];
-            const bool hal = (c * 128 + tb) > 0;
-            float r0 = hal ? bf2f(pc[(long)(tb - 3) * NINP]) : 0.f, r1 = hal ? bf2f(pc[(long)(tb - 2) * NINP]) : 0.f, r2 = hal ? bf2f(pc[(long)(tb - 1) * NINP]) : 0.f;
-            LAS bf16* dstn = (which == 0 ? Bn : Cn);
-            const bf16* pcc = pc + (long)tb * NINP;
-#pragma unroll 4
-            for (int i = 0; i < 64; ++i, pcc += NINP) { const float r3 = bf2f(*pcc); const float val = silu(bias + w0 * r0 + w1 * r1 + w2 * r2 + w3 * r3); r0 = r1; r1 = r2; r2 = r3;
-                if (OUT) dstn[(tb + i) * 136 + ch] = (bf16)f2bf(val); else Cn[ch * 136 + tb + i] = (bf16)f2bf(val); }
-        }
-    }
-    __syncthreads();
+        if (!OUT && lane == 63) ((float*)(p.ws + WS_DEC_S))[(b * 16 + headw) * 64 + c] = __expf(a1);
+#pragma unroll
+        for (int i = 0; i < (OUT ? 8 : 4); ++i) { const int e = tid + 512 * i, which = e >> 11, e2 = e & 2047;
+            *(LAS u32x4*)((which ? Cn : Bn) + (e2 >> 4) * 136 + 8 * (e2 & 15)) = braw[i]; }
+    }
+    LBAR();
+    LAS bf16* csrc = cwhich ? Cn : Bn;
+    if (cact && cseg == 1) { r0 = bf2f(csrc[61 * 136 + cch]); r1 = bf2f(csrc[62 * 136 + cch]); r2 = bf2f(csrc[63 * 136 + cch]); }
+    LBAR();
+    if (cact) {
+        const float w0 = p.conv_w[ccol], w1 = p.conv_w[XBC_W + ccol], w2 = p.conv_w[2 * XBC_W + ccol], w3 = p.conv_w[3 * XBC_W + ccol], bias = p.conv_b[ccol];
+        const int tb = 64 * cseg;
+#pragma unroll 8
+        for (int i = 0; i < 64; ++i) { const float r3 = bf2f(csrc[(tb + i) * 136 + cch]); const float val = silu(bias + w0 * r0 + w1 * r1 + w2 * r2 + w3 * r3); r0 = r1; r1 = r2; r2 = r3;
+            if (OUT) csrc[(tb + i) * 136 + cch] = (bf16)f2bf(val); else Cn[cch * 136 + tb + i] = (bf16)f2bf(val); }
+    }
+    LBAR();
     f32x4 cb[8];
     if (OUT) {
 #pragma unroll
         for (int n8 = 0; n8 < 8; ++n8) cb[n8] = mma_lds(Cn + 16 * wave * 136, 136, Bn + 16 * n8 * 136, 136, 128, (f32x4){0.f, 0.f, 0.f, 0.f}, lane);
-        __syncthreads();
+        LBAR();
     }
     float ssq[4] = {0.f, 0.f, 0.f, 0.f};
+    float dmask[4];
+#pragma unroll
+    for (int j = 0; j < 4; ++j) dmask[j] = (r <= 4 * q + j) ? 1.0f : 0.0f;
+    const int pp = tid & 63, xseg = tid >> 6, xtb = 16 * xseg;
     for (int hh = 0; hh < 8; ++hh) {
-        const int head = g * 8 + hh;
+        const int head = g * 8 + hh, xcol = g * 512 + hh * 64;
+        const bf16* stS = (const bf16*)(p.ws + WS_ST_S); const unsigned so = (unsigned)((b * 16 + head) * 64 + c) * 8192u;
+        u32x4 xraw[2], pvr[2]; unsigned short zreg[16]; unsigned short hraw = 0;
+#pragma unroll
+        for (int i = 0; i < 2; ++i) { const int e = tid + 512 * i; xraw[i] = G16(proj, rowb + (e >> 3) * NINP + C_XBC + xcol + 8 * (e & 7)); }
+        if (tid < 192 && !first) hraw = G2(proj, rowb - (3 - (tid >> 6)) * NINP + C_XBC + xcol + pp);
+        if (OUT) {
+#pragma unroll
+            for (int i = 0; i < 2; ++i) { const int e = tid + 512 * i; pvr[i] = G16(stS, so + (e >> 4) * 128 + 8 * (e & 15)); }
+        }
+#pragma unroll
+        for (int i = 0; i < 2; ++i) { const int e = tid + 512 * i; *(LAS u32x4*)(xsN + (e >> 3) * 72 + 8 * (e & 7)) = xraw[i]; }
+        if (tid < 192) hal[tid] = hraw;
+        if (OUT) {
+#pragma unroll
+            for (int i = 0; i < 2; ++i) { const int e = tid + 512 * i; *(LAS u32x4*)(PV + (e >> 4) * 136 + 8 * (e & 15)) = pvr[i]; }
+        }
+        LBAR();
+        float x0, x1, x2;
+        if (xseg == 0) { x0 = bf2f(hal[pp]); x1 = bf2f(hal[64 + pp]); x2 = bf2f(hal[128 + pp]); }
+        else { x0 = bf2f(xsN[(xtb - 3) * 72 + pp]); x1 = bf2f(xsN[(xtb - 2) * 72 + pp]); x2 = bf2f(xsN[(xtb - 1) * 72 + pp]); }
+        LBAR();
         {
-            const int pp = tid & 63, seg = tid >> 6, col = g * 512 + hh * 64 + pp, tb = 16 * seg;
-            const bf16* pc = proj + row0 * NINP + C_XBC + col;
+            const int col = xcol + pp;
             const float w0 = p.conv_w[col], w1 = p.conv_w[XBC_W + col], w2 = p.conv_w[2 * XBC_W + col], w3 = p.conv_w[3 * XBC_W + col], bias = p.conv_b[col];
-            const bool hal = (c * 128 + tb) > 0;
-            float r0 = hal ? bf2f(pc[(long)(tb - 3) * NINP]) : 0.f, r1 = hal ? bf2f(pc[(long)(tb - 2) * NINP]) : 0.f, r2 = hal ? bf2f(pc[(long)(tb - 1) * NINP]) : 0.f;
             const float alast = acs[hh * 128 + 127];
             unsigned w[8]; float prev = 0.f;
-            const bf16* pcc = pc + (long)tb * NINP;
-#pragma unroll
-            for (int i = 0; i < 16; ++i, pcc += NINP) { const float r3 = bf2f(*pcc); const float val = silu(bias + w0 * r0 + w1 * r1 + w2 * r2 + w3 * r3); r0 = r1; r1 = r2; r2 = r3;
-                const int s = tb + i; float xv = val * dtl[hh * 128 + s];
+#pragma unroll
+            for (int i = 0; i < 16; ++i) { const int s = xtb + i; const float x3 = bf2f(xsN[s * 72 + pp]); const float val = silu(bias + w0 * x0 + w1 * x1 + w2 * x2 + w3 * x3); x0 = x1; x1 = x2; x2 = x3;
+                float xv = val * dtl[hh * 128 + s];
                 if (OUT) xsN[s * 72 + pp] = (bf16)f2bf(val); else xv *= __expf(alast - acs[hh * 128 + s]);
-                if (i & 1) w[i >> 1] = pk2(prev, xv); else prev = xv; }
-            LAS u32x4* dst = (LAS u32x4*)(xT + pp * 136 + tb); dst[0] = (u32x4){w[0], w[1], w[2], w[3]}; dst[1] = (u32x4){w[4], w[5], w[6], w[7]};
-        }
+                if (i & 1) w[i >> 1] = pk2(prev, xv); else prev = xv;
+                if ((i & 3) == 3) __builtin_amdgcn_sched_barrier(0); }
+            LAS u32x4* dst = (LAS u32x4*)(xT + pp * 136 + xtb); dst[0] = (u32x4){w[0], w[1], w[2], w[3]}; dst[1] = (u32x4){w[4], w[5], w[6], w[7]};
+        }
+        __builtin_amdgcn_sched_barrier(0);
         if (OUT) {
             LAS bf16* W = Bn;
 #pragma unroll
             for (int n8 = 0; n8 < 8; ++n8)
 #pragma unroll
                 for (int j = 0; j < 4; ++j) { const int t = 16 * wave + 4 * q + j, s = 16 * n8 + r;
-                    const float val = (s <= t) ? cb[n8][j] * __expf(acs[hh * 128 + t] - acs[hh * 128 + s]) : 0.f; W[t * 136 + s] = (bf16)f2bf(val); }
-        }
-        __syncthreads();
+                    const float mk = (n8 < wave) ? 1.0f : ((n8 == wave) ? dmask[j] : 0.0f);
+                    const float val = cb[n8][j] * __expf(fminf(acs[hh * 128 + t] - acs[hh * 128 + s], 0.f)) * mk; W[t * 136 + s] = (bf16)f2bf(val);
+                    if (j == 3 && (n8 & 1)) __builtin_amdgcn_sched_barrier(0); }
+        }
+        LBAR();
         if (OUT) {
-            const bf16* prevS = (const bf16*)(p.ws + WS_ST_S) + (size_t)((b * 16 + head) * 64 + c) * 8192; const float Dk = p.d_skip[head];
-#pragma unroll 1
+            const float Dk = p.d_skip[head];
+#pragma unroll
             for (int c4 = 0; c4 < 4; ++c4) {
+#pragma unroll
+                for (int j = 0; j < 4; ++j) zreg[c4 * 4 + j] = G2(proj, rowb + (16 * wave + 4 * q + j) * NINP + C_Z + head * 64 + 16 * c4 + r);
                 const f32x4 accd = mma_lds(Bn + 16 * wave * 136, 136, xT + 16 * c4 * 136, 136, 128, (f32x4){0.f, 0.f, 0.f, 0.f}, lane);
-                const f32x4 acco = mma_lds_glb(Cn + 16 * wave * 136, 136, prevS + (size_t)(16 * c4) * 128, 128, 128, (f32x4){0.f, 0.f, 0.f, 0.f}, lane);
+                __builtin_amdgcn_sched_barrier(0);
+                const f32x4 acco = mma_lds(Cn + 16 * wave * 136, 136, PV + 16 * c4 * 136, 136, 128, (f32x4){0.f, 0.f, 0.f, 0.f}, lane);
 #pragma unroll
                 for (int j = 0; j < 4; ++j) { const int t = 16 * wave + 4 * q + j, pcol = 16 * c4 + r;
                     float y = accd[j] + __expf(acs[hh * 128 + t]) * acco[j] + Dk * bf2f(xsN[t * 72 + pcol]);
-                    const float z = bf2f(proj[(row0 + t) * NINP + C_Z + head * 64 + pcol]); y *= silu(z); ssq[j] += y * y;
-                    mixin[(row0 + t) * 2048 + 1024 + g * 512 + hh * 64 + pcol] = (bf16)f2bf(y * p.ssd_nw[g * 512 + hh * 64 + pcol]); }
+                    y *= bf2f(zreg[c4 * 4 + j]); ssq[j] += y * y;
+                    mixin[(unsigned)((row0 + t) * 2048 + 1024 + xcol + pcol)] = (bf16)f2bf(y * p.ssd_nw[xcol + pcol]); }
+                __builtin_amdgcn_sched_barrier(0);
             }
         } else {
-            bf16* Lst = (bf16*)(p.ws + WS_ST_S) + (size_t)((b * 16 + head) * 64 + c) * 8192;
+            bf16* Lst = (bf16*)(p.ws + WS_ST_S);
 #pragma unroll
             for (int c4 = 0; c4 < 4; ++c4) {
                 const f32x4 acc = mma_lds(Cn + 16 * wave * 136, 136, xT + 16 * c4 * 136, 136, 128, (f32x4){0.f, 0.f, 0.f, 0.f}, lane);
-                *(u32x2*)(Lst + (16 * c4 + r) * 128 + 16 * wave + 4 * q) = (u32x2){pk2(acc[0], acc[1]), pk2(acc[2], acc[3])};
+                *(u32x2*)(Lst + (unsigned)(so + (16 * c4 + r) * 128 + 16 * wave + 4 * q)) = (u32x2){pk2(acc[0], acc[1]), pk2(acc[2], acc[3])};
             }
         }
-        __syncthreads();
+        LBAR();
     }
     if (OUT) {
 #pragma unroll
         for (int j = 0; j < 4; ++j) { float s = ssq[j]; s += __shfl_xor(s, 1); s += __shfl_xor(s, 2); s += __shfl_xor(s, 4); s += __shfl_xor(s, 8); if (r == 0) red[16 * wave + 4 * q + j] = rsqrtf(s * (1.0f / 512.0f) + EPS); }
         __syncthreads();
         for (int e = tid; e < 128 * 64; e += 512) { const int t = e >> 6, c8 = e & 63; const float rs = red[t];
-            u32x4* ptr = (u32x4*)(mixin + (row0 + t) * 2048 + 1024 + g * 512 + 8 * c8); u32x4 w = *ptr;
+            u32x4* ptr = (u32x4*)(mixin + (unsigned)((row0 + t) * 2048 + 1024 + g * 512 + 8 * c8)); u32x4 w = *ptr;
             w.x = pk2(bflo(w.x) * rs, bfhi(w.x) * rs); w.y = pk2(bflo(w.y) * rs, bfhi(w.y) * rs); w.z = pk2(bflo(w.z) * rs, bfhi(w.z) * rs); w.w = pk2(bflo(w.w) * rs, bfhi(w.w) * rs); *ptr = w; }
-        __syncthreads();
+        LBAR();
     }
 }
 
@@ -640,6 +657,21 @@
     }
 }
 
+#ifndef R_GEMM
+#define R_GEMM 1
+#endif
+#ifndef R_P0
+#define R_P0 1
+#endif
+#ifndef R_MIXA
+#define R_MIXA 1
+#endif
+#ifndef R_MIXCS
+#define R_MIXCS 1
+#endif
+#ifndef R_MIXC
+#define R_MIXC 1
+#endif
 #ifndef MIX_MODE
 #define MIX_MODE 1
 #endif
@@ -657,7 +689,7 @@
     bf16* WIN = (bf16*)(p.ws + WS_WIN); bf16* WOUT = (bf16*)(p.ws + WS_WOUT); bf16* WGU = (bf16*)(p.ws + WS_WGU); bf16* WDN = (bf16*)(p.ws + WS_WDN);
     bf16* XN = (bf16*)(p.ws + WS_XN); bf16* PROJ = (bf16*)(p.ws + WS_PROJ); bf16* HID = (bf16*)(p.ws + WS_PROJ); bf16* MIXO = (bf16*)(p.ws + WS_ST); bf16* FF = (bf16*)(p.ws + WS_ST);
 
-    {
+    for (int rep = 0; rep < R_P0; ++rep) {
         LAS float* scr = (LAS float*)(lds + wave * 16384);
         constexpr int I_IN = 32 * (NINP / 32), I_OUT = 32 * (D / 32), I_G = 32 * (DFF / 32), I_DN = (DFF / 64) * (D / 32);
         constexpr int NITEMS = I_IN + I_OUT + 2 * I_G + I_DN;
@@ -669,31 +701,36 @@
             if (r < I_G) { const int nb = DFF / 32, kb = r / nb, n0 = 32 * (r % nb); transpose_item(p.w_up, D, DFF, WGU, 64 * kb, n0, 256 * (n0 >> 7) + 128 + (n0 & 127), scr, lane); continue; } r -= I_G;
             { const int nb = D / 32, kb = r / nb, n0 = 32 * (r % nb); transpose_item(p.w_down, DFF, D, WDN, 64 * kb, n0, n0, scr, lane); }
         }
+        if (blockIdx.x == 0) for (int i = tid; i < 1024; i += 512) ((float*)(p.ws + WS_LB))[i] = 1.0f / (1.0f + expf(p.lb_logits[1024 + i] - p.lb_logits[i]));
         for (int m = gw; m < M; m += NGW) rms_row_to_bf16(p.x + (size_t)m * D, p.pre_mix_w, XN + (size_t)m * D, lane);
     }
     grid.sync();
     {
-        pg8::Gemm g{XN, WIN, M, NINP, D}; pg8::StaticOrder S; S.init(M, NINP, G, (int)blockIdx.x); pg8::EpiBf16 E{PROJ, NINP};
-        pg8::gemm_phase<pg8::EpiBf16, pg8::StaticOrder, true, true>(lds, g, S, E);
+        pg8::Gemm g{XN, WIN, M, NINP, D}; pg8::StaticOrder S; S.init(M, NINP, G, (int)blockIdx.x, R_GEMM); pg8::EpiProj E{PROJ, NINP, (const float*)(p.ws + WS_LB), p.dt_bias};
+        pg8::gemm_phase<pg8::EpiProj, pg8::StaticOrder, true, true>(lds, g, S, E);
     }
     GSYNC();
     if (MIX_MODE != 0) {
-        if (MIX_MODE != 3) for (int u = blockIdx.x; u < 256; u += G) ssd_unit<false>(lds, p, u);
-        if (MIX_MODE != 2) for (int u = blockIdx.x; u < 2048; u += G) hgrn_unit<false>(lds, p, u);
+        for (int rep = 0; rep < R_MIXA; ++rep) {
+            if (rep) GSYNC();
+            if (MIX_MODE != 3) for (int u = blockIdx.x; u < 256; u += G) ssd_unit<false>(lds, p, u);
+            if (MIX_MODE != 2) for (int u = blockIdx.x; u < 2048; u += G) hgrn_unit<false>(lds, p, u);
+        }
         GSYNC();
         state_scan(p, (int)blockIdx.x * 512 + tid, G * 512);
         GSYNC();
-        if (MIX_MODE != 3) for (int u = blockIdx.x; u < 256; u += G) ssd_unit<true>(lds, p, u);
-        if (MIX_MODE != 2) for (int u = blockIdx.x; u < 2048; u += G) hgrn_unit<true>(lds, p, u);
-    }
-    if (MIX_MODE == 0 || MIX_MODE == 3) { if (blockIdx.x < 16) naive_hgrn(lds, p, (int)blockIdx.x); }
-    if (MIX_MODE == 0 || MIX_MODE == 2) { if (blockIdx.x >= 16 && blockIdx.x < 20) naive_ssd(lds, p, (int)blockIdx.x - 16); }
+        for (int rep = 0; rep < R_MIXC; ++rep) {
+            if (MIX_MODE != 3) for (int u = blockIdx.x; u < 256 * R_MIXCS; u += G) ssd_unit<true>(lds, p, u & 255);
+            if (MIX_MODE != 2) for (int u = blockIdx.x; u < 2048; u += G) hgrn_unit<true>(lds, p, u);
+        }
+    }
     GSYNC();
     {
-        pg8::Gemm g{XN, WOUT, M, D, D}; pg8::StaticOrder S; S.init(M, D, G, (int)blockIdx.x); pg8::EpiBf16 E{MIXO, D};
+        pg8::Gemm g{XN, WOUT, M, D, D}; pg8::StaticOrder S; S.init(M, D, G, (int)blockIdx.x, R_GEMM); pg8::EpiBf16 E{MIXO, D};
         pg8::gemm_phase<pg8::EpiBf16, pg8::StaticOrder, true, true>(lds, g, S, E);
     }
     GSYNC();
+    for (int rep = 0; rep < R_P0; ++rep)
     for (int m = gw; m < M; m += NGW) {
         const float* xr = p.x + (size_t)m * D; const bf16* mr = MIXO + (size_t)m * D; float* orow = p.out + (size_t)m * D; bf16* xn = XN + (size_t)m * D;
         u32x4 mw[4]; float ss = 0.f;
@@ -719,12 +756,12 @@
     }
     GSYNC();
     {
-        pg8::Gemm g{XN, WGU, M, NGU, D}; pg8::StaticOrder S; S.init(M, NGU, G, (int)blockIdx.x); pg8::EpiSwiglu E{HID, DFF};
+        pg8::Gemm g{XN, WGU, M, NGU, D}; pg8::StaticOrder S; S.init(M, NGU, G, (int)blockIdx.x, R_GEMM); pg8::EpiSwiglu E{HID, DFF};
         pg8::gemm_phase<pg8::EpiSwiglu, pg8::StaticOrder, true, true>(lds, g, S, E);
     }
     GSYNC();
     {
-        pg8::Gemm g{HID, WDN, M, D, DFF}; pg8::StaticOrder S; S.init(M, D, G, (int)blockIdx.x); pg8::EpiBf16 E{FF, D};
+        pg8::Gemm g{HID, WDN, M, D, DFF}; pg8::StaticOrder S; S.init(M, D, G, (int)blockIdx.x, R_GEMM); pg8::EpiBf16 E{FF, D};
         pg8::gemm_phase<pg8::EpiBf16, pg8::StaticOrder, true, true>(lds, g, S, E);
     }
     GSYNC();
```

Result: faster. 1.966 ms (-8.8%).
